# Performance work log

Measured on AMD Instinct MI355X. Metric: run time of the kernel, lower is better.

## Reference

```python
"""One inference step of a hybrid decoder trunk (DEPTH layers, here 1) serving a prompt group and a sample group with shared weights.

Each layer: RMSNorm -> one combined input projection whose columns are partitioned among
  (A) native sparse attention (NSA): compressed-block, top-k selected-block (gathered) and sliding-window branches,
      each with its own K/V projection, combined by per-head sigmoid gates, T5 relative-position bias on all logits;
  (B) HGRN2 gated linear recurrence with state expansion (per-token exact, evaluated in chunks);
  each branch widened with a SiLU gate path, projected to D_MODEL, merged by per-channel sigmoid gates,
  one output projection, residual add. One final RMSNorm.

Inputs:
  x_prompt (BATCH, SEQ, D_MODEL), x_sample (DEC_BATCH, DEC_SEQ, D_MODEL)
  cache_cmp_k / cache_cmp_v / cache_sel_k / cache_sel_v : (DEPTH, N_POOL, PAGE_SIZE, NSA_KV, NSA_HD), paged full K/V rows
  state_win_k / state_win_v : (DEPTH, DEC_BATCH, WIN_BUF, NSA_KV, NSA_HD), WIN_BUF = min(WINDOW, PAST_LEN)
  state_hgrn : (DEPTH, DEC_BATCH, HG_HEADS, HG_DK, HG_DV)
  page_table : (DEC_BATCH, N_PAGES) int32, N_PAGES = PAST_LEN // PAGE_SIZE
Output tuple:
  (y_prompt (BATCH, SEQ, D_MODEL), y_sample (DEC_BATCH, DEC_SEQ, D_MODEL),
   p_cmp_k, p_cmp_v, p_sel_k, p_sel_v : (DEPTH, BATCH, SEQ, NSA_KV, NSA_HD) new K/V rows of the prompt,
   p_win_k, p_win_v : (DEPTH, BATCH, min(WINDOW, SEQ), NSA_KV, NSA_HD) window buffers left by the prompt,
   p_hgrn : (DEPTH, BATCH, HG_HEADS, HG_DK, HG_DV) final recurrent state of the prompt,
   s_cmp_k, s_cmp_v, s_sel_k, s_sel_v : (DEPTH, DEC_BATCH, DEC_SEQ, NSA_KV, NSA_HD) new K/V rows of the sample tokens,
   s_win_k, s_win_v : (DEPTH, DEC_BATCH, WIN_BUF, NSA_KV, NSA_HD) updated window buffers,
   s_hgrn : (DEPTH, DEC_BATCH, HG_HEADS, HG_DK, HG_DV) updated recurrent state)
"""
import math
import jax, jax.numpy as jnp
from jax import lax
import numpy as np

D_MODEL = 1024
BATCH = 8
SEQ = 2048
DEPTH = 1
DEC_BATCH = 128
DEC_SEQ = 4
PAST_LEN = 2048
PAGE_SIZE = 128

NSA_HEADS = 8
NSA_KV = 2
NSA_HD = 64
NSA_REP = NSA_HEADS // NSA_KV
CMP_LEN = 32
CMP_STRIDE = 16
CMP_HID = 64
SEL_BLOCK = 64
SEL_TOPN = 8
WINDOW = 512
Q_BLOCK = 128
HG_HEADS = 4
HG_DK = 128
HG_DV = 128
HG_CHUNK = 64
N_BUCKETS = 32
MAX_DIST = 128
EPS = 1e-6
NEG = -1e30
FORCED = 1e9

A_WIDTH = NSA_HEADS * NSA_HD
A_KV = NSA_KV * NSA_HD
B_WIDTH = HG_HEADS * HG_DV
B_KEY = HG_HEADS * HG_DK
SPLIT_SIZES = (A_WIDTH, 6 * A_KV, 3 * NSA_HEADS, A_WIDTH, B_KEY, B_KEY, B_WIDTH, B_WIDTH, D_MODEL, D_MODEL)
IN_COLS = sum(SPLIT_SIZES)


def rmsnorm(x, g):
    x32 = x.astype(jnp.float32)
    return x32 * lax.rsqrt(jnp.mean(x32 * x32, axis=-1, keepdims=True) + EPS) * g.astype(jnp.float32)


def t5_bucket(rel):
    n = jnp.maximum(rel, 0)
    exact = N_BUCKETS // 2
    nf = jnp.maximum(n, 1).astype(jnp.float32)
    large = exact + (jnp.log(nf / exact) / math.log(MAX_DIST / exact) * (N_BUCKETS - exact)).astype(jnp.int32)
    large = jnp.minimum(large, N_BUCKETS - 1)
    return jnp.where(n < exact, n, large)


def masked_softmax(s, mask):
    s = jnp.where(mask, s.astype(jnp.float32), NEG)
    p = jax.nn.softmax(s, axis=-1)
    return jnp.where(mask, p, 0.0)


def compress(kv, pos, w1, w2):
    B, L = kv.shape[:2]
    nc = (L - CMP_LEN) // CMP_STRIDE + 1
    idx = np.arange(nc)[:, None] * CMP_STRIDE + np.arange(CMP_LEN)[None, :]
    blk = kv[:, idx] + pos[:, None, :]
    blk = jnp.swapaxes(blk, 2, 3).reshape(B, nc, NSA_KV, CMP_LEN * NSA_HD)
    out = jax.nn.silu(blk @ w1) @ w2
    end = jnp.asarray(np.arange(nc) * CMP_STRIDE + CMP_LEN - 1, jnp.int32)
    return out, end


def cover_matrix(nc, nb):
    cs = np.arange(nc) * CMP_STRIDE
    ce = cs + CMP_LEN
    bs = np.arange(nb) * SEL_BLOCK
    be = bs + SEL_BLOCK
    ov = np.clip(np.minimum(ce[:, None], be[None, :]) - np.maximum(cs[:, None], bs[None, :]), 0, None) / CMP_STRIDE
    return jnp.asarray(ov, jnp.float32)


def nsa_context(kc, vc, ks, vs, pos_k, w1_k, w2_k, pos_v, w1_v, w2_v):
    B, L = kc.shape[:2]
    k_cmp, cend = compress(kc, pos_k, w1_k, w2_k)
    v_cmp, _ = compress(vc, pos_v, w1_v, w2_v)
    pad = (-L) % SEL_BLOCK
    nb = (L + pad) // SEL_BLOCK
    padw = ((0, 0), (0, pad), (0, 0), (0, 0))
    ks_blk = jnp.pad(ks, padw).reshape(B, nb, SEL_BLOCK, NSA_KV, NSA_HD)
    vs_blk = jnp.pad(vs, padw).reshape(B, nb, SEL_BLOCK, NSA_KV, NSA_HD)
    return (k_cmp, v_cmp, cend, cover_matrix(k_cmp.shape[1], nb), ks_blk, vs_blk)


def nsa_attend(q, gates, qpos, kc, vc, cmp_end, cover, ks_blk, vs_blk, kw, vw, kwpos, rel_bias):
    B, T = q.shape[:2]
    qg = q.reshape(B, T, NSA_KV, NSA_REP, NSA_HD).transpose(0, 2, 3, 1, 4) * (NSA_HD ** -0.5)
    table = rel_bias.T.reshape(NSA_KV, NSA_REP, N_BUCKETS)
    sc = jnp.einsum('bgrtd,bngd->bgrtn', qg, kc) + table[:, :, t5_bucket(qpos[:, None] - cmp_end[None, :])]
    pc = masked_softmax(sc, cmp_end[None, :] <= qpos[:, None])
    o_cmp = jnp.einsum('bgrtn,bngd->bgrtd', pc, vc)
    imp = jnp.einsum('bgrtn,nj->bgtj', pc, cover)
    nb = ks_blk.shape[1]
    j = jnp.arange(nb)[None, :]
    cur = (qpos // SEL_BLOCK)[:, None]
    valid = j * SEL_BLOCK <= qpos[:, None]
    forced = (j == 0) | (j == cur) | (j == cur - 1)
    score = jnp.where(valid, jnp.where(forced, FORCED, imp), -1.0)
    _, idx = lax.top_k(score, min(SEL_TOPN, nb))
    n_sel = idx.shape[-1]
    sel_ok = idx * SEL_BLOCK <= qpos[None, None, :, None]
    b_ix = jnp.arange(B)[:, None, None, None]
    g_ix = jnp.arange(NSA_KV)[None, :, None, None]
    ksg = ks_blk.transpose(0, 3, 1, 2, 4)[b_ix, g_ix, idx]
    vsg = vs_blk.transpose(0, 3, 1, 2, 4)[b_ix, g_ix, idx]
    kpos = idx[..., None] * SEL_BLOCK + jnp.arange(SEL_BLOCK)
    ms = (kpos <= qpos[None, None, :, None, None]) & sel_ok[..., None]
    bk = t5_bucket(qpos[None, None, :, None, None] - kpos)
    bias_s = table[jnp.arange(NSA_KV).reshape(1, NSA_KV, 1, 1, 1, 1),
                   jnp.arange(NSA_REP).reshape(1, 1, NSA_REP, 1, 1, 1), bk[:, :, None]]
    ss = jnp.einsum('bgrtd,bgtnsd->bgrtns', qg, ksg) + bias_s
    nk = n_sel * SEL_BLOCK
    ps = masked_softmax(ss.reshape(B, NSA_KV, NSA_REP, T, nk), ms.reshape(B, NSA_KV, 1, T, nk))
    o_sel = jnp.einsum('bgrtk,bgtkd->bgrtd', ps, vsg.reshape(B, NSA_KV, T, nk, NSA_HD))
    rel_w = qpos[:, None] - kwpos[None, :]
    mw = (rel_w >= 0) & (rel_w < WINDOW) & (kwpos[None, :] >= 0)
    sw = jnp.einsum('bgrtd,blgd->bgrtl', qg, kw) + table[:, :, t5_bucket(rel_w)]
    o_win = jnp.einsum('bgrtl,blgd->bgrtd', masked_softmax(sw, mw), vw)
    g = jax.nn.sigmoid(gates.astype(jnp.float32)).reshape(B, T, 3, NSA_KV, NSA_REP).transpose(2, 0, 3, 4, 1)[..., None]
    o = g[0] * o_cmp + g[1] * o_sel + g[2] * o_win
    return o.transpose(0, 3, 1, 2, 4).reshape(B, T, A_WIDTH)


def hgrn2_scan(q, k, v, g, S0):
    B, T, H, _ = q.shape
    C = math.gcd(T, HG_CHUNK)
    nC = T // C
    def to_chunks(a):
        return a.reshape(B, nC, C, H, a.shape[-1]).transpose(1, 0, 3, 2, 4)
    tri = jnp.tril(jnp.ones((C, C), bool))[:, :, None]
    def step(S, xs):
        qc, kc, vc, gc = xs
        G = jnp.cumsum(gc, axis=2)
        o_inter = jnp.einsum('bhtd,bhde->bhte', qc * jnp.exp(G), S)
        D = jnp.where(tri, G[:, :, :, None, :] - G[:, :, None, :, :], -jnp.inf)
        A = jnp.einsum('bhtd,bhtsd,bhsd->bhts', qc, jnp.exp(D), kc)
        o = o_inter + jnp.einsum('bhts,bhse->bhte', A, vc)
        Gl = G[:, :, -1, :]
        S = jnp.exp(Gl)[..., None] * S + jnp.einsum('bhsd,bhse->bhde', kc * jnp.exp(Gl[:, :, None, :] - G), vc)
        return S, o
    S, o = lax.scan(step, S0, (to_chunks(q), to_chunks(k), to_chunks(v), to_chunks(g)))
    return o.transpose(1, 0, 3, 2, 4).reshape(B, T, H, -1), S


def hgrn2_branch(qB, fB, iB, zB, S0, lb, norm_g):
    B, T, _ = qB.shape
    shp = (B, T, HG_HEADS, HG_DK)
    lbh = lb.reshape(HG_HEADS, HG_DK)
    f = lbh + (1.0 - lbh) * jax.nn.sigmoid(fB.astype(jnp.float32).reshape(shp))
    o, S = hgrn2_scan(qB.astype(jnp.float32).reshape(shp), 1.0 - f,
                      iB.astype(jnp.float32).reshape(B, T, HG_HEADS, HG_DV), jnp.log(f), S0)
    o = o * lax.rsqrt(jnp.mean(o * o, axis=-1, keepdims=True) + EPS)
    return o.reshape(B, T, B_WIDTH) * norm_g * jax.nn.silu(zB), S


def project_inputs(x, norm_g, w_in):
    offs = np.cumsum(SPLIT_SIZES)[:-1].tolist()
    return jnp.split(rmsnorm(x, norm_g) @ w_in, offs, axis=-1)


def merge_out(x, oA, oB, mA, mB, w_ba, w_bb, w_out):
    y = jax.nn.sigmoid(mA) * (oA @ w_ba) + jax.nn.sigmoid(mB) * (oB @ w_bb)
    return x + y @ w_out


def layer_prompt(x, norm_g, w_in, pos_k, w1_k, w2_k, pos_v, w1_v, w2_v, rel_bias, lb, hg_norm_g, w_ba, w_bb, w_out):
    B, T, _ = x.shape
    qA, kvA, gA, zA, qB, fB, iB, zB, mA, mB = project_inputs(x, norm_g, w_in)
    q = qA.reshape(B, T, NSA_HEADS, NSA_HD)
    kc, vc, ks, vs, kw, vw = [a.reshape(B, T, NSA_KV, NSA_HD) for a in jnp.split(kvA, 6, axis=-1)]
    ctx = nsa_context(kc, vc, ks, vs, pos_k, w1_k, w2_k, pos_v, w1_v, w2_v)
    padw = ((0, 0), (WINDOW, 0), (0, 0), (0, 0))
    kw_pad = jnp.pad(kw, padw)
    vw_pad = jnp.pad(vw, padw)
    nq = T // Q_BLOCK
    qb = jnp.swapaxes(q.reshape(B, nq, Q_BLOCK, NSA_HEADS, NSA_HD), 0, 1)
    gb = jnp.swapaxes(gA.reshape(B, nq, Q_BLOCK, 3 * NSA_HEADS), 0, 1)
    def one_block(args):
        q_i, g_i, b = args
        start = b * Q_BLOCK
        qpos = start + jnp.arange(Q_BLOCK)
        kwb = lax.dynamic_slice_in_dim(kw_pad, start, WINDOW + Q_BLOCK, axis=1)
        vwb = lax.dynamic_slice_in_dim(vw_pad, start, WINDOW + Q_BLOCK, axis=1)
        kwpos = start - WINDOW + jnp.arange(WINDOW + Q_BLOCK)
        return nsa_attend(q_i, g_i, qpos, *ctx, kwb, vwb, kwpos, rel_bias)
    oA = lax.map(one_block, (qb, gb, jnp.arange(nq)))
    oA = jnp.swapaxes(oA, 0, 1).reshape(B, T, A_WIDTH) * jax.nn.silu(zA)
    S0 = jnp.zeros((B, HG_HEADS, HG_DK, HG_DV), jnp.float32)
    oB, S = hgrn2_branch(qB, fB, iB, zB, S0, lb, hg_norm_g)
    h = merge_out(x, oA, oB, mA, mB, w_ba, w_bb, w_out)
    wb = min(WINDOW, T)
    return h, (kc, vc, ks, vs, kw[:, T - wb:], vw[:, T - wb:], S)


def layer_sample(x, ck, cv, sk, sv, wk, wv, S0, page_table, norm_g, w_in, pos_k, w1_k, w2_k, pos_v, w1_v, w2_v,
                 rel_bias, lb, hg_norm_g, w_ba, w_bb, w_out):
    B, T, _ = x.shape
    qA, kvA, gA, zA, qB, fB, iB, zB, mA, mB = project_inputs(x, norm_g, w_in)
    q = qA.reshape(B, T, NSA_HEADS, NSA_HD)
    kc, vc, ks, vs, kw, vw = [a.reshape(B, T, NSA_KV, NSA_HD) for a in jnp.split(kvA, 6, axis=-1)]
    def with_past(cache, new):
        past = cache[page_table].reshape(B, -1, NSA_KV, NSA_HD)
        return jnp.concatenate([past, new], axis=1)
    ctx = nsa_context(with_past(ck, kc), with_past(cv, vc), with_past(sk, ks), with_past(sv, vs),
                      pos_k, w1_k, w2_k, pos_v, w1_v, w2_v)
    wb = wk.shape[1]
    kw_all = jnp.concatenate([wk, kw], axis=1)
    vw_all = jnp.concatenate([wv, vw], axis=1)
    kwpos = PAST_LEN - wb + jnp.arange(wb + T)
    qpos = PAST_LEN + jnp.arange(T)
    oA = nsa_attend(q, gA, qpos, *ctx, kw_all, vw_all, kwpos, rel_bias) * jax.nn.silu(zA)
    oB, S = hgrn2_branch(qB, fB, iB, zB, S0.astype(jnp.float32), lb, hg_norm_g)
    h = merge_out(x, oA, oB, mA, mB, w_ba, w_bb, w_out)
    return h, (kc, vc, ks, vs, kw_all[:, T:], vw_all[:, T:], S)


def setup_inputs(seed: int = 0) -> dict:
    key = jax.random.key(seed)
    k = jax.random.split(key, 32)
    n_pages = PAST_LEN // PAGE_SIZE
    n_pool = (DEC_BATCH * n_pages * 5) // 4
    win_buf = min(WINDOW, PAST_LEN)
    def nrm(kk, shape, s):
        return jax.random.normal(kk, shape, jnp.float32) * s
    pshape = (DEPTH, n_pool, PAGE_SIZE, NSA_KV, NSA_HD)
    wshape = (DEPTH, DEC_BATCH, win_buf, NSA_KV, NSA_HD)
    page_table = jax.random.permutation(k[9], n_pool)[:DEC_BATCH * n_pages].reshape(DEC_BATCH, n_pages).astype(jnp.int32)
    return {
        'x_prompt': nrm(k[0], (BATCH, SEQ, D_MODEL), 1.0),
        'x_sample': nrm(k[1], (DEC_BATCH, DEC_SEQ, D_MODEL), 1.0),
        'cache_cmp_k': nrm(k[2], pshape, 1.0),
        'cache_cmp_v': nrm(k[3], pshape, 1.0),
        'cache_sel_k': nrm(k[4], pshape, 1.0),
        'cache_sel_v': nrm(k[5], pshape, 1.0),
        'state_win_k': nrm(k[6], wshape, 1.0),
        'state_win_v': nrm(k[7], wshape, 1.0),
        'state_hgrn': nrm(k[8], (DEPTH, DEC_BATCH, HG_HEADS, HG_DK, HG_DV), 1.0),
        'page_table': page_table,
        'norm_g': 1.0 + nrm(k[10], (DEPTH, D_MODEL), 0.02),
        'w_in': nrm(k[11], (DEPTH, D_MODEL, IN_COLS), D_MODEL ** -0.5),
        'cmp_pos_k': nrm(k[12], (DEPTH, CMP_LEN, NSA_HD), 0.5),
        'cmp_w1_k': nrm(k[13], (DEPTH, CMP_LEN * NSA_HD, CMP_HID), (CMP_LEN * NSA_HD) ** -0.5),
        'cmp_w2_k': nrm(k[14], (DEPTH, CMP_HID, NSA_HD), 1.5 * CMP_HID ** -0.5),
        'cmp_pos_v': nrm(k[15], (DEPTH, CMP_LEN, NSA_HD), 0.5),
        'cmp_w1_v': nrm(k[16], (DEPTH, CMP_LEN * NSA_HD, CMP_HID), (CMP_LEN * NSA_HD) ** -0.5),
        'cmp_w2_v': nrm(k[17], (DEPTH, CMP_HID, NSA_HD), 1.5 * CMP_HID ** -0.5),
        'rel_bias': nrm(k[18], (N_BUCKETS, NSA_HEADS), 0.5),
        'hg_lower': nrm(k[19], (DEPTH + 1, B_KEY), 1.0),
        'hg_norm_g': 1.0 + nrm(k[20], (DEPTH, B_WIDTH), 0.02),
        'w_branch_a': nrm(k[21], (DEPTH, A_WIDTH, D_MODEL), A_WIDTH ** -0.5),
        'w_branch_b': nrm(k[22], (DEPTH, B_WIDTH, D_MODEL), B_WIDTH ** -0.5),
        'w_out': nrm(k[23], (DEPTH, D_MODEL, D_MODEL), D_MODEL ** -0.5),
        'final_g': 1.0 + nrm(k[24], (D_MODEL,), 0.02),
    }


def reference(x_prompt, x_sample, cache_cmp_k, cache_cmp_v, cache_sel_k, cache_sel_v, state_win_k, state_win_v,
              state_hgrn, page_table, norm_g, w_in, cmp_pos_k, cmp_w1_k, cmp_w2_k, cmp_pos_v, cmp_w1_v, cmp_w2_v,
              rel_bias, hg_lower, hg_norm_g, w_branch_a, w_branch_b, w_out, final_g):
    lower = jnp.cumsum(jax.nn.softmax(hg_lower.astype(jnp.float32), axis=0), axis=0)
    hp, hs = x_prompt, x_sample
    p_list, s_list = [], []
    for l in range(DEPTH):
        hp, st_p = layer_prompt(hp, norm_g[l], w_in[l], cmp_pos_k[l], cmp_w1_k[l], cmp_w2_k[l], cmp_pos_v[l],
                                cmp_w1_v[l], cmp_w2_v[l], rel_bias, lower[l], hg_norm_g[l],
                                w_branch_a[l], w_branch_b[l], w_out[l])
        hs, st_s = layer_sample(hs, cache_cmp_k[l], cache_cmp_v[l], cache_sel_k[l], cache_sel_v[l],
                                state_win_k[l], state_win_v[l], state_hgrn[l], page_table,
                                norm_g[l], w_in[l], cmp_pos_k[l], cmp_w1_k[l], cmp_w2_k[l], cmp_pos_v[l],
                                cmp_w1_v[l], cmp_w2_v[l], rel_bias, lower[l], hg_norm_g[l],
                                w_branch_a[l], w_branch_b[l], w_out[l])
        p_list.append(st_p)
        s_list.append(st_s)
    p_cmp_k, p_cmp_v, p_sel_k, p_sel_v, p_win_k, p_win_v, p_hgrn = [jnp.stack(s, axis=0) for s in zip(*p_list)]
    s_cmp_k, s_cmp_v, s_sel_k, s_sel_v, s_win_k, s_win_v, s_hgrn = [jnp.stack(s, axis=0) for s in zip(*s_list)]
    y_prompt = rmsnorm(hp, final_g).astype(x_prompt.dtype)
    y_sample = rmsnorm(hs, final_g).astype(x_sample.dtype)
    return (y_prompt, y_sample, p_cmp_k, p_cmp_v, p_sel_k, p_sel_v, p_win_k, p_win_v, p_hgrn,
            s_cmp_k, s_cmp_v, s_sel_k, s_sel_v, s_win_k, s_win_v, s_hgrn)
```

## Files before the change

kernel.hip:

```cpp
#include <hip/hip_runtime.h>
#include <hip/hip_cooperative_groups.h>
#include <cstdio>
namespace cg = cooperative_groups;

#define DI __device__ __forceinline__
typedef unsigned short u16;
typedef __attribute__((ext_vector_type(8))) short bf16x8;
typedef __attribute__((ext_vector_type(4))) short s16x4;
typedef __attribute__((ext_vector_type(16))) float f32x16;
typedef __attribute__((ext_vector_type(4))) float f32x4;
typedef __attribute__((ext_vector_type(2))) float f32x2;
typedef __attribute__((ext_vector_type(2))) __bf16 bf16x2v;
#define MFMA32(a, b, c) __builtin_amdgcn_mfma_f32_32x32x16_bf16((a), (b), (c), 0, 0, 0)
#define MFMA16(a, b, c) __builtin_amdgcn_mfma_f32_16x16x32_bf16((a), (b), (c), 0, 0, 0)

constexpr int D_MODEL = 1024, BATCH = 8, SEQ = 2048, DEC_BATCH = 128, DEC_SEQ = 4, PAST = 2048;
constexpr int NTP = BATCH * SEQ;
constexpr int NTS = DEC_BATCH * DEC_SEQ;
constexpr int NT = NTP + NTS;
constexpr int IN_COLS = 5912, NPAD = 6016;
constexpr int NSEQ = BATCH + DEC_BATCH;

constexpr size_t O_YP = 0;
constexpr size_t O_YS = O_YP + (size_t)NTP * 1024;
constexpr size_t O_PCK = O_YS + (size_t)NTS * 1024;
constexpr size_t O_PWK = O_PCK + 4 * (size_t)NTP * 128;
constexpr size_t O_PHG = O_PWK + 2 * (size_t)BATCH * 512 * 128;
constexpr size_t O_SCK = O_PHG + (size_t)BATCH * 4 * 128 * 128;
constexpr size_t O_SWK = O_SCK + 4 * (size_t)NTS * 128;
constexpr size_t O_SHG = O_SWK + 2 * (size_t)DEC_BATCH * 512 * 128;
constexpr size_t O_END = O_SHG + (size_t)DEC_BATCH * 4 * 128 * 128;

constexpr size_t al256(size_t x) { return (x + 255) & ~(size_t)255; }
constexpr size_t W_WINT = 0;
constexpr size_t W_WBAT = al256(W_WINT + (size_t)NPAD * 1024 * 2);
constexpr size_t W_WBBT = al256(W_WBAT + (size_t)1024 * 512 * 2);
constexpr size_t W_WOUTT = al256(W_WBBT + (size_t)1024 * 512 * 2);
constexpr size_t W_W1T = al256(W_WOUTT + (size_t)1024 * 1024 * 2);
constexpr size_t W_C1 = al256(W_W1T + (size_t)2 * 128 * 1024 * 2);
constexpr size_t W_XN = al256(W_C1 + 2 * 64 * 4);
constexpr size_t W_Q = al256(W_XN + (size_t)NT * 1024 * 2);
constexpr size_t W_KV = al256(W_Q + (size_t)NT * 512 * 2);
constexpr size_t W_VST = al256(W_KV + (size_t)6 * NT * 128 * 2);
constexpr size_t W_VWT = al256(W_VST + (size_t)8 * 2 * 64 * 2048 * 2);
constexpr size_t W_GATE = al256(W_VWT + (size_t)8 * 2 * 64 * 2048 * 2);
constexpr size_t W_ZA = al256(W_GATE + (size_t)NT * 24 * 4);
constexpr size_t W_QB = al256(W_ZA + (size_t)NT * 512 * 2);
constexpr size_t W_KB = al256(W_QB + (size_t)NT * 512 * 2);
constexpr size_t W_GB = al256(W_KB + (size_t)NT * 512 * 2);
constexpr size_t W_VB = al256(W_GB + (size_t)NT * 512 * 4);
constexpr size_t W_ZB = al256(W_VB + (size_t)NT * 512 * 2);
constexpr size_t W_SA = al256(W_ZB + (size_t)NT * 512 * 2);
constexpr size_t W_SB = al256(W_SA + (size_t)NT * 1024 * 2);
constexpr size_t W_KCMP = al256(W_SB + (size_t)NT * 1024 * 2);
constexpr size_t W_VCMP = al256(W_KCMP + (size_t)NSEQ * 2 * 128 * 64 * 2);
constexpr size_t W_VCMPT = al256(W_VCMP + (size_t)NSEQ * 2 * 128 * 64 * 2);
constexpr size_t W_OA = al256(W_VCMPT + (size_t)8 * 2 * 64 * 128 * 2);
constexpr size_t W_OB = al256(W_OA + (size_t)NT * 512 * 2);
constexpr size_t W_Y = al256(W_OB + (size_t)NT * 512 * 2);
constexpr size_t W_SS = al256(W_Y + (size_t)NT * 1024 * 2);
constexpr size_t W_ORAW = al256(W_SS + (size_t)NT * 16 * 4);
constexpr size_t W_OSS = al256(W_ORAW + (size_t)NTP * 512 * 4);
constexpr size_t W_QG = al256(W_OSS + (size_t)NTP * 8 * 4);
constexpr size_t W_DST = al256(W_QG + (size_t)NTP * 512 * 2);
constexpr size_t W_DEC = al256(W_DST + (size_t)1024 * 128 * 128 * 4);
constexpr size_t W_SPT = al256(W_DEC + (size_t)1024 * 128 * 4);
constexpr size_t W_BAR = al256(W_SPT + (size_t)1024 * 128 * 128 * 2);
constexpr size_t W_END = al256(W_BAR + 3456 * 4);

struct Params {
  const float* x_prompt; const float* x_sample;
  const float* cck; const float* ccv; const float* csk; const float* csv;
  const float* swk; const float* swv; const float* shg; const int* pt;
  const float* norm_g; const float* w_in;
  const float* pos_k; const float* w1_k; const float* w2_k;
  const float* pos_v; const float* w1_v; const float* w2_v;
  const float* rel_bias; const float* hg_lower; const float* hg_norm_g;
  const float* w_ba; const float* w_bb; const float* w_out; const float* final_g;
  float* out; char* ws;
};

DI unsigned pk2(float a, float b) { f32x2 v = {a, b}; bf16x2v r = __builtin_convertvector(v, bf16x2v); return __builtin_bit_cast(unsigned, r); }
DI u16 f2bf(float a) { return (u16)(pk2(a, 0.f) & 0xffffu); }
DI float bf2f(u16 v) { return __uint_as_float(((unsigned)v) << 16); }
DI float bflo(unsigned v) { return __uint_as_float(v << 16); }
DI float bfhi(unsigned v) { return __uint_as_float(v & 0xffff0000u); }
constexpr float LOG2E = 1.4426950408889634f;
DI float sigmoidf_(float x) { return 1.f / (1.f + __expf(-x)); }
DI float siluf_(float x) { return x / (1.f + __expf(-x)); }
DI int otid() { int t = threadIdx.x & 255; asm volatile("" : "+v"(t)); return t; }
DI int otid512() { int t = threadIdx.x; asm volatile("" : "+v"(t)); return t; }
DI int crow(int reg, int h) { return (reg & 3) + 8 * (reg >> 2) + 4 * h; }
DI float wave_sum(float v) {
#pragma unroll
  for (int o = 32; o >= 1; o >>= 1) v += __shfl_xor(v, o);
  return v;
}
DI float wave_max(float v) {
#pragma unroll
  for (int o = 32; o >= 1; o >>= 1) v = fmaxf(v, __shfl_xor(v, o));
  return v;
}

__device__ const unsigned char T5B[128] = {
  0,1,2,3,4,5,6,7,8,9,10,11,12,13,14,15,
  16,16,16,17,17,18,18,18,19,19,19,20,20,20,20,21,
  21,21,21,22,22,22,22,22,23,23,23,23,23,23,24,24,
  24,24,24,24,25,25,25,25,25,25,25,26,26,26,26,26,
  26,26,26,27,27,27,27,27,27,27,27,27,27,28,28,28,
  28,28,28,28,28,28,28,29,29,29,29,29,29,29,29,29,
  29,29,29,30,30,30,30,30,30,30,30,30,30,30,30,30,
  30,31,31,31,31,31,31,31,31,31,31,31,31,31,31,31};

DI void transpose_tile(const float* __restrict__ src, int ldsrc, int K, int N, int k0, int n0,
                       u16* __restrict__ dst, int lddst, int dst_row_off, int dst_k0, int winperm, float* tl) {
  const int tid = otid();
  __syncthreads();
  {
    const int n = tid & 63, kb = tid >> 6;
#pragma unroll
    for (int i = 0; i < 16; ++i) {
      const int kk = kb + 4 * i;
      float v = 0.f;
      if (n0 + n < N && k0 + kk < K) v = src[(size_t)(k0 + kk) * ldsrc + n0 + n];
      tl[kk * 65 + n] = v;
    }
  }
  __syncthreads();
  {
    const int k = (tid & 31) * 2, nb = tid >> 5;
#pragma unroll
    for (int i = 0; i < 8; ++i) {
      const int nn = nb + 8 * i;
      int n = n0 + nn;
      if (n < N) {
        if (winperm) n = (n < 1280) ? n : ((n < 1304) ? (5888 + n - 1280) : (n - 24));
        const unsigned v = pk2(tl[k * 65 + nn], tl[(k + 1) * 65 + nn]);
        *(unsigned*)(dst + (size_t)(dst_row_off + n) * lddst + dst_k0 + k) = v;
      }
    }
  }
}

constexpr int P0_WIN = 16 * 93;
constexpr int P0_WBA = 8 * 16, P0_WBB = 8 * 16, P0_WOUT = 16 * 16, P0_W1 = 32 * 2;
constexpr int P0_TR = P0_WIN + P0_WBA + P0_WBB + P0_WOUT + P0_W1;
constexpr int P0_C1 = 2;
constexpr int P0_NORM = NT / 4;
constexpr int P0_WCP = 2 * DEC_BATCH;
constexpr int P0_PAD = NPAD - IN_COLS;
constexpr int P0_TOTAL = P0_TR + P0_C1 + P0_NORM + P0_WCP + P0_PAD;

DI void phase0_item(const Params& p, int it, char* lds) {
  const int tid = otid(), lane = tid & 63, wave = tid >> 6;
  float* tl = (float*)lds;
  if (it < P0_TR) {
    if (it < P0_WIN) {
      const int kt = it / 93, nt = it % 93;
      transpose_tile(p.w_in, IN_COLS, 1024, IN_COLS, kt * 64, nt * 64, (u16*)(p.ws + W_WINT), 1024, 0, kt * 64, 1, tl);
      return;
    }
    it -= P0_WIN;
    if (it < P0_WBA) { const int kt = it / 16, nt = it % 16;
      transpose_tile(p.w_ba, 1024, 512, 1024, kt * 64, nt * 64, (u16*)(p.ws + W_WBAT), 512, 0, kt * 64, 0, tl); return; }
    it -= P0_WBA;
    if (it < P0_WBB) { const int kt = it / 16, nt = it % 16;
      transpose_tile(p.w_bb, 1024, 512, 1024, kt * 64, nt * 64, (u16*)(p.ws + W_WBBT), 512, 0, kt * 64, 0, tl); return; }
    it -= P0_WBB;
    if (it < P0_WOUT) { const int kt = it / 16, nt = it % 16;
      transpose_tile(p.w_out, 1024, 1024, 1024, kt * 64, nt * 64, (u16*)(p.ws + W_WOUTT), 1024, 0, kt * 64, 0, tl); return; }
    it -= P0_WOUT;
    { const int kv = it >> 5, kt = it & 31;
      const float* w1 = kv ? p.w1_v : p.w1_k;
      transpose_tile(w1, 64, 2048, 64, kt * 64, 0, (u16*)(p.ws + W_W1T) + (size_t)kv * 128 * 1024, 1024,
                     (kt >= 16) ? 64 : 0, (kt & 15) * 64, 0, tl); return; }
  }
  it -= P0_TR;
  if (it < P0_C1) {
    const float* pos = it ? p.pos_v : p.pos_k; const float* w1 = it ? p.w1_v : p.w1_k;
    const int j = tid & 63, part = tid >> 6;
    float s = 0.f;
    for (int i = part * 512; i < part * 512 + 512; ++i) s += pos[i] * w1[(size_t)i * 64 + j];
    __syncthreads();
    tl[part * 64 + j] = s;
    __syncthreads();
    if (tid < 64) ((float*)(p.ws + W_C1))[it * 64 + tid] = tl[tid] + tl[64 + tid] + tl[128 + tid] + tl[192 + tid];
    return;
  }
  it -= P0_C1;
  if (it < P0_NORM) {
    const int row = it * 4 + wave;
    const float* x = (row < NTP) ? (p.x_prompt + (size_t)row * 1024) : (p.x_sample + (size_t)(row - NTP) * 1024);
    float4 v[4]; float ss = 0.f;
#pragma unroll
    for (int i = 0; i < 4; ++i) { v[i] = *(const float4*)(x + (i * 64 + lane) * 4); ss += v[i].x * v[i].x + v[i].y * v[i].y + v[i].z * v[i].z + v[i].w * v[i].w; }
    ss = wave_sum(ss);
    const float rs = rsqrtf(ss * (1.f / 1024.f) + 1e-6f);
    u16* xn = (u16*)(p.ws + W_XN) + (size_t)row * 1024;
#pragma unroll
    for (int i = 0; i < 4; ++i) {
      const float4 g = *(const float4*)(p.norm_g + (i * 64 + lane) * 4);
      uint2 o; o.x = pk2(v[i].x * rs * g.x, v[i].y * rs * g.y); o.y = pk2(v[i].z * rs * g.z, v[i].w * rs * g.w);
      *(uint2*)(xn + (i * 64 + lane) * 4) = o;
    }
    return;
  }
  it -= P0_NORM;
  if (it < P0_WCP) {
    const int kv = it / DEC_BATCH, b = it % DEC_BATCH;
    const float4* src = (const float4*)((kv ? p.swv : p.swk) + ((size_t)b * 512 + 4) * 128);
    float4* dst = (float4*)(p.out + O_SWK + (size_t)kv * DEC_BATCH * 512 * 128 + (size_t)b * 512 * 128);
    for (int i = tid; i < 508 * 32; i += 256) dst[i] = src[i];
    return;
  }
  it -= P0_WCP;
  { u16* d = (u16*)(p.ws + W_WINT) + (size_t)(IN_COLS + it) * 1024; *(uint2*)(d + tid * 4) = make_uint2(0u, 0u); }
}

constexpr int GST = 72;
struct LoadBf16 {
  const u16* base; int ld;
  DI uint4 load(int row, int ch, int kt) const { return *(const uint4*)(base + (size_t)row * ld + kt * 64 + ch * 8); }
};
struct LoadCellBf16 {
  const u16* base;
  DI uint4 load(int row, int ch, int kt) const { return *(const uint4*)(base + (size_t)(row * 16 + kt) * 128 + ch * 8); }
};
struct LoadCellPage {
  const float* cache; const int* pt; int g;
  DI uint4 load(int row, int ch, int kt) const {
    const int pos = row * 16 + kt; const int page = pt[pos >> 7];
    const float* s = cache + (((size_t)page * 128 + (pos & 127)) * 2 + g) * 64 + ch * 8;
    const float4 a = *(const float4*)s, b = *(const float4*)(s + 4);
    uint4 r; r.x = pk2(a.x, a.y); r.y = pk2(a.z, a.w); r.z = pk2(b.x, b.y); r.w = pk2(b.z, b.w); return r;
  }
};

template <int NI, class AL, class BL>
DI void gemm_main(f32x16 (&acc)[2][NI], const AL& al, const BL& bl, int nkt, char* lds) {
  u16* sA = (u16*)lds; u16* sB = sA + 128 * GST;
  const int tid = otid(), lane = tid & 63, wave = tid >> 6, wm = wave >> 1, wn = wave & 1;
  const int lrow = tid >> 3, lch = tid & 7, r = lane & 31, h = lane >> 5;
  uint4 ra[4], rb[2 * NI];
#pragma unroll
  for (int i = 0; i < 4; ++i) ra[i] = al.load(lrow + 32 * i, lch, 0);
#pragma unroll
  for (int i = 0; i < 2 * NI; ++i) rb[i] = bl.load(lrow + 32 * i, lch, 0);
  for (int kt = 0; kt < nkt; ++kt) {
    __syncthreads();
#pragma unroll
    for (int i = 0; i < 4; ++i) *(uint4*)(sA + (lrow + 32 * i) * GST + lch * 8) = ra[i];
#pragma unroll
    for (int i = 0; i < 2 * NI; ++i) *(uint4*)(sB + (lrow + 32 * i) * GST + lch * 8) = rb[i];
    __syncthreads();
    if (kt + 1 < nkt) {
#pragma unroll
      for (int i = 0; i < 4; ++i) ra[i] = al.load(lrow + 32 * i, lch, kt + 1);
#pragma unroll
      for (int i = 0; i < 2 * NI; ++i) rb[i] = bl.load(lrow + 32 * i, lch, kt + 1);
    }
#pragma unroll
    for (int s = 0; s < 4; ++s) {
      bf16x8 a[2], bb[NI];
#pragma unroll
      for (int mi = 0; mi < 2; ++mi) a[mi] = *(const bf16x8*)(sA + (wm * 64 + mi * 32 + r) * GST + s * 16 + 8 * h);
#pragma unroll
      for (int ni = 0; ni < NI; ++ni) bb[ni] = *(const bf16x8*)(sB + (wn * 32 * NI + ni * 32 + r) * GST + s * 16 + 8 * h);
#pragma unroll
      for (int mi = 0; mi < 2; ++mi)
#pragma unroll
        for (int ni = 0; ni < NI; ++ni) acc[mi][ni] = MFMA32(a[mi], bb[ni], acc[mi][ni]);
    }
  }
}

typedef __attribute__((address_space(1))) const unsigned gptr_t;
typedef __attribute__((address_space(3))) unsigned lptr_t;
template <int NI>
DI void gemm_glds(f32x16 (&acc)[2][NI], const u16* A, int lda, const u16* B, int ldb, int nkt, char* lds) {
  const int tid = otid(), lane = tid & 63, wave = tid >> 6, wm = wave >> 1, wn = wave & 1;
  const int r = lane & 31, h = lane >> 5;
  const int lr = (wave << 3) + (lane >> 3);
  const int lc = (lane & 7) ^ ((lane >> 3) & 7) ^ (wave & 1);
  const u16* ga = A + (size_t)lr * lda + lc * 8;
  const u16* gb = B + (size_t)lr * ldb + lc * 8;
  const int sw = (lane & 7) ^ ((lane >> 3) & 1);
  constexpr int STAGE = 16384 + 8192 * NI;
#define GLDS_ISSUE(buf, kt_) do { \
    char* sa_ = lds + (buf) * STAGE + tid * 16; \
    _Pragma("unroll") for (int i_ = 0; i_ < 4; ++i_) \
      __builtin_amdgcn_global_load_lds((gptr_t*)(ga + (size_t)(32 * i_) * lda + (kt_) * 64), (lptr_t*)(sa_ + i_ * 4096), 16, 0, 0); \
    _Pragma("unroll") for (int i_ = 0; i_ < 2 * NI; ++i_) \
      __builtin_amdgcn_global_load_lds((gptr_t*)(gb + (size_t)(32 * i_) * ldb + (kt_) * 64), (lptr_t*)(sa_ + 16384 + i_ * 4096), 16, 0, 0); \
  } while (0)
  __syncthreads();
  GLDS_ISSUE(0, 0);
#pragma unroll 1
  for (int kt = 0; kt < nkt; ++kt) {
    asm volatile("s_waitcnt vmcnt(0)" ::: "memory");
    __syncthreads();
    if (kt + 1 < nkt) GLDS_ISSUE((kt + 1) & 1, kt + 1);
    const char* sA = lds + (kt & 1) * STAGE; const char* sB = sA + 16384;
#pragma unroll
    for (int s = 0; s < 4; ++s) {
      const int co = ((2 * s + h) ^ sw) << 4;
      bf16x8 a[2], bb[NI];
#pragma unroll
      for (int mi = 0; mi < 2; ++mi) a[mi] = *(const bf16x8*)(sA + (wm * 64 + mi * 32 + r) * 128 + co);
#pragma unroll
      for (int ni = 0; ni < NI; ++ni) bb[ni] = *(const bf16x8*)(sB + (wn * 32 * NI + ni * 32 + r) * 128 + co);
#pragma unroll
      for (int mi = 0; mi < 2; ++mi)
#pragma unroll
        for (int ni = 0; ni < NI; ++ni) acc[mi][ni] = MFMA32(a[mi], bb[ni], acc[mi][ni]);
    }
  }
#undef GLDS_ISSUE
  __syncthreads();
}
template <int NI>
DI void zero_acc(f32x16 (&acc)[2][NI]) {
#pragma unroll
  for (int a = 0; a < 2; ++a)
#pragma unroll
    for (int b = 0; b < NI; ++b)
#pragma unroll
      for (int i = 0; i < 16; ++i) acc[a][b][i] = 0.f;
}

constexpr int G1_MT = NT / 128, G1_NT = NPAD / 128;
constexpr int P1_GEMM = G1_MT * G1_NT;
constexpr int P1_CMP = DEC_BATCH * 2 * 2;
constexpr int P1_TOTAL = P1_CMP + P1_GEMM;

DI void proj_tile(const Params& p, int tm, int tn, char* lds, bool store_ok) {
  f32x16 acc[2][2]; zero_acc<2>(acc);
  gemm_glds<2>(acc, (const u16*)(p.ws + W_XN) + (size_t)tm * 128 * 1024, 1024, (const u16*)(p.ws + W_WINT) + (size_t)tn * 128 * 1024, 1024, 16, lds);
  const int tid = otid(), lane = tid & 63, wave = tid >> 6, wm = wave >> 1, wn = wave & 1, r = lane & 31, h = lane >> 5;
  const bool samp = tm >= 128;
  if (!store_ok) return;
#pragma unroll
  for (int mi = 0; mi < 2; ++mi)
#pragma unroll
    for (int ni = 0; ni < 2; ++ni) {
      const int c = wn * 64 + ni * 32 + r;
      const int row0 = tm * 128 + wm * 64 + mi * 32;
      if (tn < 4) {
        u16* d = (u16*)(p.ws + W_Q) + tn * 128 + c;
#pragma unroll
        for (int i = 0; i < 16; ++i) d[(size_t)(row0 + crow(i, h)) * 512] = f2bf(acc[mi][ni][i] * (0.125f * LOG2E));
      } else if (tn < 10) {
        const int kvg = tn - 4;
        u16* d = (u16*)(p.ws + W_KV) + (size_t)kvg * NT * 128 + c;
#pragma unroll
        for (int i = 0; i < 16; ++i) {
          const int row = row0 + crow(i, h); const float v = acc[mi][ni][i];
          d[(size_t)row * 128] = f2bf(v);
          if (!samp) {
            if (kvg < 4) p.out[O_PCK + (size_t)kvg * NTP * 128 + (size_t)row * 128 + c] = v;
            else { const int t = row & 2047, b = row >> 11;
              if (t >= 1536) p.out[O_PWK + (size_t)(kvg - 4) * BATCH * 512 * 128 + ((size_t)b * 512 + t - 1536) * 128 + c] = v; }
          } else {
            const int srow = row - NTP;
            if (kvg < 4) p.out[O_SCK + (size_t)kvg * NTS * 128 + (size_t)srow * 128 + c] = v;
            else p.out[O_SWK + (size_t)(kvg - 4) * DEC_BATCH * 512 * 128 + ((size_t)(srow >> 2) * 512 + 508 + (srow & 3)) * 128 + c] = v;
          }
        }
        if (!samp && (kvg == 3 || kvg == 5)) {
          u16* vt = (u16*)(p.ws + (kvg == 3 ? W_VST : W_VWT));
          const int b = row0 >> 11, t0 = row0 & 2047, g = c >> 6, dd = c & 63;
          u16* drow = vt + ((size_t)(b * 2 + g) * 64 + dd) * 2048 + t0;
#pragma unroll
          for (int q = 0; q < 4; ++q) {
            uint2 o; o.x = pk2(acc[mi][ni][4 * q], acc[mi][ni][4 * q + 1]); o.y = pk2(acc[mi][ni][4 * q + 2], acc[mi][ni][4 * q + 3]);
            *(uint2*)(drow + 8 * q + 4 * h) = o;
          }
        }
      } else if (tn < 14 || (tn >= 26 && tn < 30)) {
        const bool isA = tn < 14; const int cc = (isA ? tn - 10 : tn - 26) * 128 + c;
        u16* d = (u16*)(p.ws + (isA ? W_ZA : W_ZB)) + cc;
#pragma unroll
        for (int i = 0; i < 16; ++i) d[(size_t)(row0 + crow(i, h)) * 512] = f2bf(siluf_(acc[mi][ni][i]));
      } else if (tn < 18 || (tn >= 22 && tn < 26)) {
        const bool isQ = tn < 18; const int cc = (isQ ? tn - 14 : tn - 22) * 128 + c;
        u16* d = (u16*)(p.ws + (isQ ? W_QB : W_VB)) + cc;
#pragma unroll
        for (int i = 0; i < 16; ++i) d[(size_t)(row0 + crow(i, h)) * 512] = f2bf(acc[mi][ni][i]);
      } else if (tn < 22) {
        const int cc = (tn - 18) * 128 + c;
        const float a0 = p.hg_lower[cc], a1 = p.hg_lower[512 + cc];
        const float lb = 1.f / (1.f + __expf(a1 - a0));
        u16* dk = (u16*)(p.ws + W_KB) + cc; float* dg = (float*)(p.ws + W_GB) + cc;
#pragma unroll
        for (int i = 0; i < 16; ++i) {
          const size_t row = row0 + crow(i, h);
          const float sg = sigmoidf_(acc[mi][ni][i]);
          const float f = lb + (1.f - lb) * sg;
          dg[row * 512] = __logf(f);
          dk[row * 512] = f2bf((1.f - lb) * (1.f - sg));
        }
      } else if (tn < 46) {
        const bool isA = tn < 38; const int cc = (isA ? tn - 30 : tn - 38) * 128 + c;
        u16* d = (u16*)(p.ws + (isA ? W_SA : W_SB)) + cc;
#pragma unroll
        for (int i = 0; i < 16; ++i) d[(size_t)(row0 + crow(i, h)) * 1024] = f2bf(sigmoidf_(acc[mi][ni][i]));
      } else {
        if (c < 24) {
          float* d = (float*)(p.ws + W_GATE) + c;
#pragma unroll
          for (int i = 0; i < 16; ++i) d[(size_t)(row0 + crow(i, h)) * 24] = sigmoidf_(acc[mi][ni][i]);
        }
      }
    }
}

template <class AL>
DI void comp_tile(const Params& p, const AL& al, int seq, int g, int kv, char* lds) {
  f32x16 acc[2][2]; zero_acc<2>(acc);
  LoadBf16 bl{(const u16*)(p.ws + W_W1T) + (size_t)kv * 128 * 1024, 1024};
  gemm_main<2>(acc, al, bl, 16, lds);
  const int tid = otid(), lane = tid & 63, wave = tid >> 6, wm = wave >> 1, wn = wave & 1, r = lane & 31, h = lane >> 5;
  float* T = (float*)lds;
  float* w2s = T + 128 * 65;
  const float* c1 = (const float*)(p.ws + W_C1) + kv * 64;
  const float* w2 = kv ? p.w2_v : p.w2_k;
  __syncthreads();
  for (int i = tid; i < 4096; i += 256) w2s[i] = w2[i];
  if (wn == 1) {
#pragma unroll
    for (int mi = 0; mi < 2; ++mi)
#pragma unroll
      for (int ni = 0; ni < 2; ++ni)
#pragma unroll
        for (int i = 0; i < 16; ++i) T[(wm * 64 + mi * 32 + crow(i, h)) * 65 + ni * 32 + r] = acc[mi][ni][i];
  }
  __syncthreads();
  if (wn == 0) {
#pragma unroll
    for (int mi = 0; mi < 2; ++mi)
#pragma unroll
      for (int ni = 0; ni < 2; ++ni)
#pragma unroll
        for (int i = 0; i < 16; ++i) {
          const int n = wm * 64 + mi * 32 + crow(i, h), j = ni * 32 + r;
          float hv = 0.f;
          if (n < 127) hv = siluf_(acc[mi][ni][i] + T[(n + 1) * 65 + j] + c1[j]);
          acc[mi][ni][i] = hv;
        }
  }
  __syncthreads();
  if (wn == 0) {
#pragma unroll
    for (int mi = 0; mi < 2; ++mi)
#pragma unroll
      for (int ni = 0; ni < 2; ++ni)
#pragma unroll
        for (int i = 0; i < 16; ++i) T[(wm * 64 + mi * 32 + crow(i, h)) * 65 + ni * 32 + r] = acc[mi][ni][i];
  }
  __syncthreads();
  {
    const int n = tid >> 1, eh = tid & 1;
    float o[32];
#pragma unroll
    for (int e = 0; e < 32; ++e) o[e] = 0.f;
#pragma unroll 2
    for (int j = 0; j < 64; ++j) {
      const float hv = T[n * 65 + j];
#pragma unroll
      for (int e = 0; e < 32; ++e) o[e] += hv * w2s[j * 64 + eh * 32 + e];
    }
    u16* dst = (u16*)(p.ws + (kv ? W_VCMP : W_KCMP)) + ((size_t)(seq * 2 + g) * 128 + n) * 64 + eh * 32;
#pragma unroll
    for (int e = 0; e < 32; e += 2) *(unsigned*)(dst + e) = pk2(o[e], o[e + 1]);
    if (kv == 1 && seq < BATCH) {
      u16* dt = (u16*)(p.ws + W_VCMPT) + ((size_t)(seq * 2 + g) * 64 + eh * 32) * 128 + n;
#pragma unroll
      for (int e = 0; e < 32; ++e) dt[(size_t)e * 128] = f2bf(o[e]);
    }
  }
  __syncthreads();
}

DI void phase1_item(const Params& p, int it, char* lds) {
  if (it < P1_CMP) {
    const int kv = it & 1, g = (it >> 1) & 1, b = it >> 2;
    LoadCellPage al{kv ? p.ccv : p.cck, p.pt + b * 16, g};
    comp_tile(p, al, BATCH + b, g, kv, lds);
    return;
  }
  it -= P1_CMP;
  const int tm = it / G1_NT, tn = it % G1_NT;
  proj_tile(p, tm, tn, lds, true);
}


DI void hgrn_sample_item(const Params& p, int it, char* lds) {
  const int b = it >> 2, h = it & 3, tid = otid(), lane = tid & 63, wave = tid >> 6;
  float* sf = (float*)lds; float* sk = sf + 512; float* sq = sk + 512; float* sv = sq + 512; float* so = sv + 512;
  __syncthreads();
  for (int i = tid; i < 512; i += 256) {
    const int t = i >> 7, c = i & 127; const size_t off = (size_t)(NTP + b * 4 + t) * 512 + h * 128 + c;
    sf[i] = __expf(((const float*)(p.ws + W_GB))[off]);
    sk[i] = bf2f(((const u16*)(p.ws + W_KB))[off]);
    sq[i] = bf2f(((const u16*)(p.ws + W_QB))[off]);
    sv[i] = bf2f(((const u16*)(p.ws + W_VB))[off]);
  }
  __syncthreads();
  const int e = tid & 127, dh = tid >> 7;
  const float* S0 = p.shg + (size_t)(b * 4 + h) * 128 * 128;
  float* S1 = p.out + O_SHG + (size_t)(b * 4 + h) * 128 * 128;
  const float v0 = sv[e], v1 = sv[128 + e], v2 = sv[256 + e], v3 = sv[384 + e];
  float o0 = 0.f, o1 = 0.f, o2 = 0.f, o3 = 0.f;
#pragma unroll 4
  for (int d = dh * 64; d < dh * 64 + 64; ++d) {
    float st = S0[(size_t)d * 128 + e];
    st = sf[d] * st + sk[d] * v0;             o0 += sq[d] * st;
    st = sf[128 + d] * st + sk[128 + d] * v1; o1 += sq[128 + d] * st;
    st = sf[256 + d] * st + sk[256 + d] * v2; o2 += sq[256 + d] * st;
    st = sf[384 + d] * st + sk[384 + d] * v3; o3 += sq[384 + d] * st;
    S1[(size_t)d * 128 + e] = st;
  }
  so[(dh * 4 + 0) * 128 + e] = o0; so[(dh * 4 + 1) * 128 + e] = o1; so[(dh * 4 + 2) * 128 + e] = o2; so[(dh * 4 + 3) * 128 + e] = o3;
  __syncthreads();
  {
    const int t = wave; const size_t row = (size_t)(NTP + b * 4 + t);
    const float a0 = so[t * 128 + lane] + so[(4 + t) * 128 + lane];
    const float a1 = so[t * 128 + 64 + lane] + so[(4 + t) * 128 + 64 + lane];
    const float ss = wave_sum(a0 * a0 + a1 * a1);
    const float rs = rsqrtf(ss * (1.f / 128.f) + 1e-6f);
    const u16* zb = (const u16*)(p.ws + W_ZB) + row * 512 + h * 128; u16* ob = (u16*)(p.ws + W_OB) + row * 512 + h * 128;
    ob[lane] = f2bf(a0 * rs * p.hg_norm_g[h * 128 + lane] * bf2f(zb[lane]));
    ob[64 + lane] = f2bf(a1 * rs * p.hg_norm_g[h * 128 + 64 + lane] * bf2f(zb[64 + lane]));
  }
}

typedef __attribute__((address_space(3))) s16x4 lds_s16x4;
DI s16x4 tr_read(const u16* ptr) { return __builtin_amdgcn_ds_read_tr16_b64_v4i16((lds_s16x4*)ptr); }
DI bf16x8 cat8(s16x4 lo, s16x4 hi) { return __builtin_shufflevector(lo, hi, 0, 1, 2, 3, 4, 5, 6, 7); }
constexpr int HST = 136;

DI void hgrn_h1_item(const Params& p, int it, char* lds) {
  const int c = it & 31, h = (it >> 5) & 3, b = it >> 7;
  const int tid = otid(), lane = tid & 63, w = __builtin_amdgcn_readfirstlane(tid >> 6), half = tid >> 7;
  const int c16 = lane & 15, hq = lane >> 4, tq = c16 >> 2, tp = c16 & 3;
  const int d = tid & 127, col = h * 128 + d;
  u16* Qe = (u16*)lds; u16* Ke = Qe + 64 * HST; u16* Vv = Ke + 64 * HST; u16* Am = Vv + 64 * HST;
  float* Rr = (float*)(Am + 64 * 72); float* G63 = Rr + 128;
  const u16* qB = (const u16*)(p.ws + W_QB); const u16* kB = (const u16*)(p.ws + W_KB); const u16* vB = (const u16*)(p.ws + W_VB);
  const float* gB = (const float*)(p.ws + W_GB);
  const size_t tok0 = (size_t)b * 2048 + c * 64;
  __syncthreads();
  float G[32];
  {
    float run = 0.f;
#pragma unroll
    for (int i = 0; i < 32; ++i) { run += gB[(tok0 + half * 32 + i) * 512 + col]; G[i] = run; }
    if (half == 0) Rr[d] = run;
  }
#pragma unroll
  for (int i = 0; i < 4; ++i) {
    const int idx = tid + 256 * i, s_ = idx >> 4, cc = idx & 15;
    *(uint4*)(Vv + s_ * HST + cc * 8) = *(const uint4*)(vB + (tok0 + s_) * 512 + h * 128 + cc * 8);
  }
  __syncthreads();
  {
    const float R = Rr[d];
    const float base = half ? R : 0.f;
    u16* qg = (u16*)(p.ws + W_QG);
#pragma unroll
    for (int i = 0; i < 32; ++i) {
      const int t = half * 32 + i;
      const float gt = base + G[i];
      const float q = bf2f(qB[(tok0 + t) * 512 + col]), k = bf2f(kB[(tok0 + t) * 512 + col]);
      const float dq = fminf(fmaxf(gt - R, -80.f), 80.f);
      Qe[t * HST + d] = f2bf(q * __expf(dq));
      Ke[t * HST + d] = f2bf(k * __expf(-dq));
      qg[(tok0 + t) * 512 + col] = f2bf(q * __expf(gt));
    }
    if (half == 1) G63[d] = base + G[31];
  }
  __syncthreads();
  for (int j = 0; j <= w; ++j) {
    f32x4 x = f32x4{0.f, 0.f, 0.f, 0.f};
#pragma unroll
    for (int ks = 0; ks < 4; ++ks) {
      const bf16x8 a = *(const bf16x8*)(Qe + (16 * w + c16) * HST + ks * 32 + 8 * hq);
      const bf16x8 bb = *(const bf16x8*)(Ke + (16 * j + c16) * HST + ks * 32 + 8 * hq);
      x = MFMA16(a, bb, x);
    }
#pragma unroll
    for (int r = 0; r < 4; ++r) {
      const bool ok = (j < w) || (c16 <= 4 * hq + r);
      Am[(16 * w + 4 * hq + r) * 72 + 16 * j + c16] = f2bf(ok ? x[r] : 0.f);
    }
  }
  if ((w & 1) == 0) {
#pragma unroll
    for (int r = 0; r < 4; ++r) Am[(16 * w + 4 * hq + r) * 72 + 16 * (w + 1) + c16] = 0;
  }
  __syncthreads();
  bf16x8 vf[2][2];
#pragma unroll
  for (int ks = 0; ks < 2; ++ks)
#pragma unroll
    for (int et = 0; et < 2; ++et) {
      const u16* base = Vv + (32 * ks + 8 * hq + tq) * HST + 32 * w + 16 * et + 4 * tp;
      vf[ks][et] = cat8(tr_read(base), tr_read(base + 4 * HST));
    }
  {
    f32x4 o[4][2];
#pragma unroll
    for (int tt = 0; tt < 4; ++tt)
#pragma unroll
      for (int et = 0; et < 2; ++et) o[tt][et] = f32x4{0.f, 0.f, 0.f, 0.f};
#pragma unroll
    for (int tt = 0; tt < 4; ++tt)
#pragma unroll
      for (int ks = 0; ks <= (tt >> 1); ++ks) {
        const bf16x8 a = *(const bf16x8*)(Am + (16 * tt + c16) * 72 + 32 * ks + 8 * hq);
#pragma unroll
        for (int et = 0; et < 2; ++et) o[tt][et] = MFMA16(a, vf[ks][et], o[tt][et]);
      }
    float* oraw = (float*)(p.ws + W_ORAW);
#pragma unroll
    for (int tt = 0; tt < 4; ++tt)
#pragma unroll
      for (int et = 0; et < 2; ++et)
#pragma unroll
        for (int r = 0; r < 4; ++r) oraw[(tok0 + 16 * tt + 4 * hq + r) * 512 + h * 128 + 32 * w + 16 * et + c16] = o[tt][et][r];
  }
  float* dst = (float*)(p.ws + W_DST) + (size_t)it * 128 * 128;
#pragma unroll
  for (int dt = 0; dt < 8; ++dt) {
    bf16x8 kt[2];
#pragma unroll
    for (int ks = 0; ks < 2; ++ks) {
      const u16* base = Ke + (32 * ks + 8 * hq + tq) * HST + 16 * dt + 4 * tp;
      kt[ks] = cat8(tr_read(base), tr_read(base + 4 * HST));
    }
    f32x4 sc2;
#pragma unroll
    for (int r = 0; r < 4; ++r) sc2[r] = __expf(G63[16 * dt + 4 * hq + r] - Rr[16 * dt + 4 * hq + r]);
#pragma unroll
    for (int et = 0; et < 2; ++et) {
      f32x4 dd = f32x4{0.f, 0.f, 0.f, 0.f};
      dd = MFMA16(kt[0], vf[0][et], dd); dd = MFMA16(kt[1], vf[1][et], dd);
      *(float4*)(dst + (size_t)(32 * w + 16 * et + c16) * 128 + 16 * dt + 4 * hq) = make_float4(dd[0] * sc2[0], dd[1] * sc2[1], dd[2] * sc2[2], dd[3] * sc2[3]);
    }
  }
  if (tid < 128) ((float*)(p.ws + W_DEC))[(size_t)it * 128 + tid] = __expf(G63[tid]);
}

constexpr int H2_ITEMS = 8 * 4 * 128 * 32 / 256;
DI void hgrn_h2_item(const Params& p, int it) {
  const int gt = it * 256 + otid(), bh = gt >> 12, e = (gt >> 5) & 127, dq = gt & 31;
  const float* dst = (const float*)(p.ws + W_DST); const float* dec = (const float*)(p.ws + W_DEC); u16* spt = (u16*)(p.ws + W_SPT);
  float4 s = make_float4(0.f, 0.f, 0.f, 0.f);
#pragma unroll 4
  for (int c = 0; c < 32; ++c) {
    const size_t idx = ((size_t)(bh * 32 + c) * 128 + e) * 128 + dq * 4;
    const float4 d4 = *(const float4*)(dst + idx);
    const float4 k4 = *(const float4*)(dec + (size_t)(bh * 32 + c) * 128 + dq * 4);
    *(uint2*)(spt + idx) = make_uint2(pk2(s.x, s.y), pk2(s.z, s.w));
    s.x = k4.x * s.x + d4.x; s.y = k4.y * s.y + d4.y; s.z = k4.z * s.z + d4.z; s.w = k4.w * s.w + d4.w;
  }
  float* So = p.out + O_PHG + (size_t)bh * 128 * 128;
  So[(size_t)(dq * 4 + 0) * 128 + e] = s.x; So[(size_t)(dq * 4 + 1) * 128 + e] = s.y;
  So[(size_t)(dq * 4 + 2) * 128 + e] = s.z; So[(size_t)(dq * 4 + 3) * 128 + e] = s.w;
}

DI void hgrn_h3_item(const Params& p, int it) {
  const int c = it & 31, h = (it >> 5) & 3, b = it >> 7;
  const int tid = otid(), lane = tid & 63, w = tid >> 6, c16 = lane & 15, hq = lane >> 4;
  const size_t tok0 = (size_t)b * 2048 + c * 64 + 16 * w;
  const u16* qg = (const u16*)(p.ws + W_QG) + (tok0 + c16) * 512 + h * 128 + 8 * hq;
  bf16x8 af[4];
#pragma unroll
  for (int ks = 0; ks < 4; ++ks) af[ks] = *(const bf16x8*)(qg + 32 * ks);
  const float* oraw = (const float*)(p.ws + W_ORAW) + (tok0 + 4 * hq) * 512 + h * 128 + c16;
  const u16* spt = (const u16*)(p.ws + W_SPT) + ((size_t)it * 128 + c16) * 128 + 8 * hq;
  f32x4 acc[8];
#pragma unroll
  for (int et = 0; et < 8; ++et) {
#pragma unroll
    for (int r = 0; r < 4; ++r) acc[et][r] = oraw[(size_t)r * 512 + 16 * et];
#pragma unroll
    for (int ks = 0; ks < 4; ++ks) {
      const bf16x8 bfr = *(const bf16x8*)(spt + (size_t)(16 * et) * 128 + 32 * ks);
      acc[et] = MFMA16(af[ks], bfr, acc[et]);
    }
  }
  const u16* zb = (const u16*)(p.ws + W_ZB) + (tok0 + 4 * hq) * 512 + h * 128 + c16;
  u16* ob = (u16*)(p.ws + W_OB) + (tok0 + 4 * hq) * 512 + h * 128 + c16;
#pragma unroll
  for (int r = 0; r < 4; ++r) {
    float v = 0.f;
#pragma unroll
    for (int et = 0; et < 8; ++et) v += acc[et][r] * acc[et][r];
    v += __shfl_xor(v, 1); v += __shfl_xor(v, 2); v += __shfl_xor(v, 4); v += __shfl_xor(v, 8);
    const float rs = rsqrtf(v * (1.f / 128.f) + 1e-6f);
#pragma unroll
    for (int et = 0; et < 8; ++et)
      ob[(size_t)r * 512 + 16 * et] = f2bf(acc[et][r] * rs * p.hg_norm_g[h * 128 + 16 * et + c16] * bf2f(zb[(size_t)r * 512 + 16 * et]));
  }
}

typedef __attribute__((address_space(3))) const float lds_cf;
template <int NR>
DI void sa_scores(const float* qrows_, const float4 (&kk)[16], float (&sc)[NR]) {
  lds_cf* qrows = (lds_cf*)qrows_; asm volatile("" : "+v"(qrows));
#pragma unroll
  for (int r = 0; r < NR; ++r) {
    float a0 = 0.f, a1 = 0.f;
#pragma unroll
    for (int dq = 0; dq < 16; dq += 2) {
      const f32x4 q0 = *(const __attribute__((address_space(3))) f32x4*)(qrows + r * 64 + dq * 4), q1 = *(const __attribute__((address_space(3))) f32x4*)(qrows + r * 64 + dq * 4 + 4);
      a0 += q0[0] * kk[dq].x + q0[1] * kk[dq].y + q0[2] * kk[dq].z + q0[3] * kk[dq].w;
      a1 += q1[0] * kk[dq + 1].x + q1[1] * kk[dq + 1].y + q1[2] * kk[dq + 1].z + q1[3] * kk[dq + 1].w;
    }
    sc[r] = a0 + a1;
    asm volatile("" : "+v"(sc[r]) :: "memory");
  }
}
DI void sa_load_f32(const float* rowp, bool ok, float4 (&kk)[16]) {
#pragma unroll
  for (int i = 0; i < 16; ++i) kk[i] = ok ? ((const float4*)rowp)[i] : make_float4(0.f, 0.f, 0.f, 0.f);
}
template <int NR>
DI void sa_softmax(float* P, int nk, int row, int sub) {
  float m = -3.0e38f;
  for (int k = sub; k < nk; k += 16) m = fmaxf(m, P[k * NR + row]);
  m = fmaxf(m, __shfl_xor(m, 1)); m = fmaxf(m, __shfl_xor(m, 2)); m = fmaxf(m, __shfl_xor(m, 4)); m = fmaxf(m, __shfl_xor(m, 8));
  float l = 0.f;
  for (int k = sub; k < nk; k += 16) { const float sv = P[k * NR + row]; const float pv = (sv > -1.0e38f) ? __builtin_amdgcn_exp2f(sv - m) : 0.f; P[k * NR + row] = pv; l += pv; }
  l += __shfl_xor(l, 1); l += __shfl_xor(l, 2); l += __shfl_xor(l, 4); l += __shfl_xor(l, 8);
  const float inv = (l > 0.f) ? 1.f / l : 0.f;
  for (int k = sub; k < nk; k += 16) P[k * NR + row] *= inv;
}

DI void sample_attn_item(const Params& p, int it, char* lds) {
  const int b = it >> 1, g = it & 1, tid = otid(), lane = tid & 63, w = __builtin_amdgcn_readfirstlane(tid >> 6);
  float* qs = (float*)lds;
  float* Sc = qs + 1024;
  float* obuf = Sc + 9216;
  float* ofin = obuf + 4096;
  float* imp = ofin + 1024;
  int* sel = (int*)(imp + 4 * 33);
  float* btab = (float*)(sel + 32);
  int* pts = (int*)(btab + 4 * 129);
  __syncthreads();
  if (tid < 16) pts[tid] = p.pt[b * 16 + tid];
  for (int i = tid; i < 1024; i += 256) { const int row = i >> 6, dd = i & 63, t = row >> 2, r = row & 3;
    qs[i] = bf2f(((const u16*)(p.ws + W_Q))[(size_t)(NTP + b * 4 + t) * 512 + (g * 4 + r) * 64 + dd]); }
  for (int i = tid; i < 4 * 129; i += 256) { const int r = i / 129, rel = i % 129; const int bk = rel < 128 ? T5B[rel] : 31; btab[i] = p.rel_bias[bk * 8 + g * 4 + r] * LOG2E; }
  __syncthreads();
  const int seq = BATCH + b;
  const float* gate = (const float*)(p.ws + W_GATE) + (size_t)(NTP + b * 4) * 24;
  const int srow = tid >> 4, ssub = tid & 15;
  if (w < 2) {
    const int n = 64 * w + lane; const bool okn = n < 127;
    float4 kk[16];
    const uint4* kp = (const uint4*)((const u16*)(p.ws + W_KCMP) + ((size_t)(seq * 2 + g) * 128 + n) * 64);
#pragma unroll
    for (int i = 0; i < 8; ++i) { const uint4 u = kp[i]; kk[2 * i] = make_float4(bflo(u.x), bfhi(u.x), bflo(u.y), bfhi(u.y)); kk[2 * i + 1] = make_float4(bflo(u.z), bfhi(u.z), bflo(u.w), bfhi(u.w)); }
    float sc[16]; sa_scores<16>(qs, kk, sc);
#pragma unroll
    for (int r = 0; r < 16; ++r) { const int rel = PAST + (r >> 2) - (16 * n + 31); sc[r] = okn ? sc[r] + btab[(r & 3) * 129 + (rel < 128 ? rel : 128)] : -3.0e38f; }
#pragma unroll
    for (int r4 = 0; r4 < 4; ++r4) *(float4*)(Sc + n * 16 + 4 * r4) = make_float4(sc[4 * r4], sc[4 * r4 + 1], sc[4 * r4 + 2], sc[4 * r4 + 3]);
  }
  __syncthreads();
  sa_softmax<16>(Sc, 128, srow, ssub);
  __syncthreads();
  {
    float o[16];
#pragma unroll
    for (int r = 0; r < 16; ++r) o[r] = 0.f;
    const u16* vc = (const u16*)(p.ws + W_VCMP) + (size_t)(seq * 2 + g) * 128 * 64 + lane;
    float vv[32];
#pragma unroll
    for (int i = 0; i < 32; ++i) { const int n = 32 * w + i; vv[i] = (n < 127) ? bf2f(vc[(size_t)n * 64]) : 0.f; }
#pragma unroll
    for (int i = 0; i < 32; ++i) {
      const int n = 32 * w + i; const float v = vv[i];
#pragma unroll
      for (int r4 = 0; r4 < 4; ++r4) { const float4 p4 = *(const float4*)(Sc + n * 16 + 4 * r4); o[4 * r4] += p4.x * v; o[4 * r4 + 1] += p4.y * v; o[4 * r4 + 2] += p4.z * v; o[4 * r4 + 3] += p4.w * v; }
    }
#pragma unroll
    for (int r = 0; r < 16; ++r) obuf[(w * 16 + r) * 64 + lane] = o[r];
  }
  if (tid < 4 * 33) {
    const int t = tid / 33, j = tid % 33; float sm = 0.f;
    for (int u = -1; u <= 3; ++u) { const int n = 4 * j + u; if (n >= 0 && n < 127) { const float4 p4 = *(const float4*)(Sc + n * 16 + 4 * t); sm += (p4.x + p4.y + p4.z + p4.w) * ((u == -1 || u == 3) ? 1.f : 2.f); } }
    imp[tid] = sm;
  }
  __syncthreads();
  for (int i = tid; i < 1024; i += 256) { const int row = i >> 6; ofin[i] = gate[(row >> 2) * 24 + g * 4 + (row & 3)] * (obuf[i] + obuf[1024 + i] + obuf[2048 + i] + obuf[3072 + i]); }
  if (tid < 4) {
    const int t = tid; int* sl = sel + t * 8; sl[0] = 0; sl[1] = 31; sl[2] = 32;
    unsigned taken = 0u;
    for (int c = 0; c < 5; ++c) {
      float best = -1.f; int bi = 1;
      for (int j = 1; j <= 30; ++j) { const float v = imp[t * 33 + j]; if (!((taken >> j) & 1u) && v > best) { best = v; bi = j; } }
      taken |= 1u << bi; sl[3 + c] = bi;
    }
  }
  __syncthreads();
  {
    float* P = Sc + w * 2048;
    const int t = w; const int* sl = sel + t * 8;
    const float* fresh_k = p.out + O_SCK + 2 * (size_t)NTS * 128 + (size_t)(b * 4) * 128 + g * 64;
    const float* fresh_v = p.out + O_SCK + 3 * (size_t)NTS * 128 + (size_t)(b * 4) * 128 + g * 64;
    float4 kk[16], kn[16];
    { const int blk = sl[0]; const float* kbase; bool okk;
      if (blk < 32) { kbase = p.csk + (((size_t)pts[blk >> 1] * 128 + (blk & 1) * 64) * 2 + g) * 64; okk = true; } else { kbase = fresh_k; okk = lane < 4; }
      sa_load_f32(kbase + (size_t)(okk ? lane : 0) * 128, okk, kk); }
    for (int jj = 0; jj < 8; ++jj) {
      const int blk = sl[jj];
      if (jj < 7) {
        const int bn = sl[jj + 1]; const float* kbase; bool okn;
        if (bn < 32) { kbase = p.csk + (((size_t)pts[bn >> 1] * 128 + (bn & 1) * 64) * 2 + g) * 64; okn = true; } else { kbase = fresh_k; okn = lane < 4; }
        sa_load_f32(kbase + (size_t)(okn ? lane : 0) * 128, okn, kn);
      }
      const bool okk = (blk < 32) || (lane < 4);
      float sc[4]; sa_scores<4>(qs + 4 * t * 64, kk, sc);
      const int rel = PAST + t - (blk * 64 + lane);
      const bool ok = okk && rel >= 0;
      const int bi = rel < 0 ? 0 : (rel < 128 ? rel : 128);
      *(float4*)(P + (jj * 64 + lane) * 4) = make_float4(ok ? sc[0] + btab[bi] : -3.0e38f, ok ? sc[1] + btab[129 + bi] : -3.0e38f,
                                                        ok ? sc[2] + btab[258 + bi] : -3.0e38f, ok ? sc[3] + btab[387 + bi] : -3.0e38f);
#pragma unroll
      for (int i = 0; i < 16; ++i) kk[i] = kn[i];
    }
    __syncthreads();
    sa_softmax<4>(P, 512, lane >> 4, lane & 15);
    __syncthreads();
    float o[4] = {0.f, 0.f, 0.f, 0.f};
    for (int jj = 0; jj < 8; ++jj) {
      const int blk = sl[jj];
      const float* vbase; int ns;
      if (blk < 32) { vbase = p.csv + (((size_t)pts[blk >> 1] * 128 + (blk & 1) * 64) * 2 + g) * 64; ns = 64; }
      else { vbase = fresh_v; ns = 4; }
#pragma unroll 1
      for (int s0 = 0; s0 < ns; s0 += 32) {
        float vv[32];
#pragma unroll
        for (int i = 0; i < 32; ++i) vv[i] = (s0 + i < ns) ? vbase[(size_t)(s0 + i) * 128 + lane] : 0.f;
#pragma unroll
        for (int i = 0; i < 32; ++i) {
          const float4 p4 = *(const float4*)(P + (jj * 64 + s0 + i) * 4);
          o[0] += p4.x * vv[i]; o[1] += p4.y * vv[i]; o[2] += p4.z * vv[i]; o[3] += p4.w * vv[i];
        }
      }
    }
#pragma unroll
    for (int r = 0; r < 4; ++r) ofin[(4 * t + r) * 64 + lane] += gate[t * 24 + 8 + g * 4 + r] * o[r];
  }
  __syncthreads();
  {
    const float* fresh_k = p.out + O_SWK + ((size_t)b * 512 + 508) * 128 + g * 64;
    const float* fresh_v = p.out + O_SWK + (size_t)DEC_BATCH * 512 * 128 + ((size_t)b * 512 + 508) * 128 + g * 64;
    for (int j = w; j < 9; j += 4) {
      const int key = j * 64 + lane; const bool okk = key < 516;
      const float* rowp = (key < 512) ? (p.swk + ((size_t)b * 512 + key) * 128 + g * 64) : (fresh_k + (size_t)(okk ? key - 512 : 0) * 128);
      float4 kk[16]; sa_load_f32(rowp, okk, kk);
      float sc[16]; sa_scores<16>(qs, kk, sc);
#pragma unroll
      for (int r = 0; r < 16; ++r) {
        const int rel = PAST + (r >> 2) - (PAST - 512 + key);
        const bool ok = okk && rel >= 0 && rel < 512;
        sc[r] = ok ? sc[r] + btab[(r & 3) * 129 + (rel < 128 ? rel : 128)] : -3.0e38f;
      }
#pragma unroll
      for (int r4 = 0; r4 < 4; ++r4) *(float4*)(Sc + key * 16 + 4 * r4) = make_float4(sc[4 * r4], sc[4 * r4 + 1], sc[4 * r4 + 2], sc[4 * r4 + 3]);
    }
    __syncthreads();
    sa_softmax<16>(Sc, 576, srow, ssub);
    __syncthreads();
    float o[16];
#pragma unroll
    for (int r = 0; r < 16; ++r) o[r] = 0.f;
    const float* vst = p.swv + (size_t)b * 512 * 128 + g * 64 + lane;
#pragma unroll 1
    for (int k0 = 129 * w; k0 < 129 * w + 129; k0 += 32) {
      float vv[32];
#pragma unroll
      for (int i = 0; i < 32; ++i) { const int key = k0 + i; vv[i] = (key >= 129 * w + 129 || key >= 516) ? 0.f : ((key < 512) ? vst[(size_t)key * 128] : fresh_v[(size_t)(key - 512) * 128 + lane]); }
#pragma unroll
      for (int i = 0; i < 32; ++i) {
        const int key = (k0 + i < 576) ? k0 + i : 575; const float v = (k0 + i < 129 * w + 129) ? vv[i] : 0.f;
#pragma unroll
        for (int r4 = 0; r4 < 4; ++r4) { const float4 p4 = *(const float4*)(Sc + key * 16 + 4 * r4); o[4 * r4] += p4.x * v; o[4 * r4 + 1] += p4.y * v; o[4 * r4 + 2] += p4.z * v; o[4 * r4 + 3] += p4.w * v; }
      }
    }
#pragma unroll
    for (int r = 0; r < 16; ++r) obuf[(w * 16 + r) * 64 + lane] = o[r];
  }
  __syncthreads();
  for (int i = tid; i < 1024; i += 256) {
    const int row = i >> 6, dd = i & 63, t = row >> 2, r = row & 3, hd = g * 4 + r; const size_t tok = (size_t)(NTP + b * 4 + t);
    const float o = ofin[i] + gate[t * 24 + 16 + hd] * (obuf[i] + obuf[1024 + i] + obuf[2048 + i] + obuf[3072 + i]);
    ((u16*)(p.ws + W_OA))[tok * 512 + hd * 64 + dd] = f2bf(o * bf2f(((const u16*)(p.ws + W_ZA))[tok * 512 + hd * 64 + dd]));
  }
  __syncthreads();
}

constexpr int P2_HP = BATCH * 4 * 32;
constexpr int P2_CMP = BATCH * 2 * 2;
constexpr int P2_SA = DEC_BATCH * 2;
constexpr int P2_HS = DEC_BATCH * 4;
constexpr int P2_TOTAL = P2_HP + P2_CMP + P2_SA + P2_HS;
DI void phase2_item(const Params& p, int it, char* lds) {
  if (it < P2_SA) { sample_attn_item(p, it, lds); return; }
  it -= P2_SA;
  if (it < P2_CMP) {
    const int kv = it & 1, g = (it >> 1) & 1, b = it >> 2;
    LoadCellBf16 al{(const u16*)(p.ws + W_KV) + (size_t)kv * NT * 128 + (size_t)b * 2048 * 128 + g * 64};
    comp_tile(p, al, b, g, kv, lds); return;
  }
  it -= P2_CMP;
  if (it < P2_HP) { hgrn_h1_item(p, it, lds); return; }
  it -= P2_HP;
  hgrn_sample_item(p, it, lds);
}

constexpr int AKS = 72, AVS = 68, ACS = 132;
DI bf16x8 pack8(const f32x16& x, int s2) {
  uint4 u; u.x = pk2(x[8 * s2], x[8 * s2 + 1]); u.y = pk2(x[8 * s2 + 2], x[8 * s2 + 3]);
  u.z = pk2(x[8 * s2 + 4], x[8 * s2 + 5]); u.w = pk2(x[8 * s2 + 6], x[8 * s2 + 7]);
  return __builtin_bit_cast(bf16x8, u);
}
DI void zero16(f32x16& x) {
#pragma unroll
  for (int i = 0; i < 16; ++i) x[i] = 0.f;
}

template <bool WIN, bool FAST>
DI void attn_tile(const u16* Kt, const u16* Vt, const float* brel_r, float cfar, const bf16x8 (&qf)[4], int qpos, int kpos0, bool lane_on,
                  float& m_run, float& l_run, f32x16 (&oacc)[2], int ql, int hh) {
  f32x16 sacc[2];
#pragma unroll
  for (int kt = 0; kt < 2; ++kt) {
    zero16(sacc[kt]);
#pragma unroll
    for (int ks = 0; ks < 4; ++ks) {
      const bf16x8 kf = *(const bf16x8*)(Kt + (32 * kt + ql) * AKS + 16 * ks + 8 * hh);
      sacc[kt] = MFMA32(kf, qf[ks], sacc[kt]);
    }
  }
  float mt = -1.0e30f;
  if (FAST) {
#pragma unroll
    for (int kt = 0; kt < 2; ++kt)
#pragma unroll
      for (int i = 0; i < 16; ++i) mt = fmaxf(mt, sacc[kt][i]);
    mt = lane_on ? mt + cfar : -1.0e30f;
  } else {
#pragma unroll
    for (int kt = 0; kt < 2; ++kt)
#pragma unroll
      for (int i = 0; i < 16; ++i) {
        const int rel = qpos - (kpos0 + 32 * kt + crow(i, hh));
        const bool ok = lane_on && rel >= 0 && (!WIN || rel < 512);
        const float sv = sacc[kt][i] + brel_r[rel < 0 ? 0 : (rel < 128 ? rel : 128)];
        sacc[kt][i] = ok ? sv : -1.0e30f;
        mt = fmaxf(mt, sacc[kt][i]);
      }
  }
  mt = fmaxf(mt, __shfl_xor(mt, 32));
  const float mn = fmaxf(m_run, mt);
  if (!__all(mn == m_run)) {
    const float alpha = __builtin_amdgcn_exp2f(m_run - mn);
    l_run *= alpha;
#pragma unroll
    for (int dt = 0; dt < 2; ++dt)
#pragma unroll
      for (int i = 0; i < 16; ++i) oacc[dt][i] *= alpha;
  }
  m_run = mn;
  float ls = 0.f;
  if (FAST) {
    const float dsh = lane_on ? cfar - mn : -1.0e30f;
#pragma unroll
    for (int kt = 0; kt < 2; ++kt)
#pragma unroll
      for (int i = 0; i < 16; ++i) { const float pv = __builtin_amdgcn_exp2f(sacc[kt][i] + dsh); sacc[kt][i] = pv; ls += pv; }
  } else {
#pragma unroll
    for (int kt = 0; kt < 2; ++kt)
#pragma unroll
      for (int i = 0; i < 16; ++i) {
        const float pv = (sacc[kt][i] > -1.0e29f) ? __builtin_amdgcn_exp2f(sacc[kt][i] - mn) : 0.f;
        sacc[kt][i] = pv; ls += pv;
      }
  }
  l_run += ls;
#pragma unroll
  for (int kt = 0; kt < 2; ++kt)
#pragma unroll
    for (int s2 = 0; s2 < 2; ++s2) {
      const bf16x8 pf = pack8(sacc[kt], s2);
#pragma unroll
      for (int dt = 0; dt < 2; ++dt) {
        const u16* vp = Vt + (32 * dt + ql) * AVS + 32 * kt + 16 * s2 + 4 * hh;
        const bf16x8 vf = cat8(*(const s16x4*)vp, *(const s16x4*)(vp + 8));
        oacc[dt] = MFMA32(vf, pf, oacc[dt]);
      }
    }
}

DI void attn_load_tile(u16* Kt, u16* Vt, const u16* ksrc  , const u16* vtsrc  ) {
  const int tid = otid512();
  {
    const int idx = tid, rw = idx >> 3, ch = idx & 7;
    *(uint4*)(Kt + rw * AKS + ch * 8) = *(const uint4*)(ksrc + (size_t)rw * 128 + ch * 8);
    const uint4 v = *(const uint4*)(vtsrc + (size_t)rw * 2048 + ch * 8);
    *(uint2*)(Vt + rw * AVS + ch * 8) = make_uint2(v.x, v.y);
    *(uint2*)(Vt + rw * AVS + ch * 8 + 4) = make_uint2(v.z, v.w);
  }
}

DI void prompt_attn_item(const Params& p, int it, char* lds) {
  const int qt = (it < 256) ? (31 - (it & 31)) : (it & 31), g = (it >> 5) & 1, b = (it >> 6) & 3 | ((it >> 8) << 2);
  const int t0 = qt * 64;
  const int tid = otid512(), lane = tid & 63, w = tid >> 6, ql = lane & 31, hh = lane >> 5, tl = ql >> 2, r = ql & 3;
  const int qpos = t0 + 8 * w + tl, head = g * 4 + r;
  const size_t tok = (size_t)b * 2048 + qpos;
  u16* Kt = (u16*)lds;
  u16* Vt = Kt + 128 * AKS;
  float* brel = (float*)(Vt + 64 * ACS);
  unsigned* wmask = (unsigned*)(brel + 4 * 129);
  const u16* Qb = (const u16*)(p.ws + W_Q);
  __syncthreads();
  for (int i = tid; i < 4 * 129; i += 512) { const int rr = i / 129, rel = i % 129; const int bk = rel < 128 ? T5B[rel] : 31; brel[i] = p.rel_bias[bk * 8 + g * 4 + rr] * LOG2E; }
  bf16x8 qf[4];
#pragma unroll
  for (int ks = 0; ks < 4; ++ks) qf[ks] = *(const bf16x8*)(Qb + tok * 512 + head * 64 + 16 * ks + 8 * hh);
  const float* gt = (const float*)(p.ws + W_GATE) + tok * 24;
  const float* brel_r = brel + r * 129;
  const float cfar = p.rel_bias[31 * 8 + head] * LOG2E;
  f32x16 of[2];
  unsigned selm;
  {
#pragma unroll
    for (int i = 0; i < 2; ++i) {
      const int idx = tid + 512 * i;
      { const int n = idx >> 3, ch = idx & 7;
        *(uint4*)(Kt + n * AKS + ch * 8) = *(const uint4*)((const u16*)(p.ws + W_KCMP) + ((size_t)(b * 2 + g) * 128 + n) * 64 + ch * 8); }
      { const int dd = idx >> 4, ch = idx & 15;
        const uint4 v = *(const uint4*)((const u16*)(p.ws + W_VCMPT) + ((size_t)(b * 2 + g) * 64 + dd) * 128 + ch * 8);
        *(uint2*)(Vt + dd * ACS + ch * 8) = make_uint2(v.x, v.y); *(uint2*)(Vt + dd * ACS + ch * 8 + 4) = make_uint2(v.z, v.w); }
    }
    __syncthreads();
    f32x16 sacc[4];
#pragma unroll
    for (int kt = 0; kt < 4; ++kt) {
      zero16(sacc[kt]);
#pragma unroll
      for (int ks = 0; ks < 4; ++ks) {
        const bf16x8 kf = *(const bf16x8*)(Kt + (32 * kt + ql) * AKS + 16 * ks + 8 * hh);
        sacc[kt] = MFMA32(kf, qf[ks], sacc[kt]);
      }
    }
    float mt = -1.0e30f;
#pragma unroll
    for (int kt = 0; kt < 4; ++kt)
#pragma unroll
      for (int i = 0; i < 16; ++i) {
        const int n = 32 * kt + crow(i, hh);
        const int rel = qpos - (16 * n + 31);
        const bool ok = rel >= 0 && n < 127;
        const float sv = sacc[kt][i] + brel_r[rel < 0 ? 0 : (rel < 128 ? rel : 128)];
        sacc[kt][i] = ok ? sv : -1.0e30f;
        mt = fmaxf(mt, sacc[kt][i]);
      }
    mt = fmaxf(mt, __shfl_xor(mt, 32));
    float ls = 0.f;
#pragma unroll
    for (int kt = 0; kt < 4; ++kt)
#pragma unroll
      for (int i = 0; i < 16; ++i) { const float pv = (sacc[kt][i] > -1.0e29f) ? __builtin_amdgcn_exp2f(sacc[kt][i] - mt) : 0.f; sacc[kt][i] = pv; ls += pv; }
    ls += __shfl_xor(ls, 32);
    const float inv = ls > 0.f ? 1.f / ls : 0.f;
#pragma unroll
    for (int kt = 0; kt < 4; ++kt)
#pragma unroll
      for (int i = 0; i < 16; ++i) sacc[kt][i] *= inv;
    f32x16 oc[2]; zero16(oc[0]); zero16(oc[1]);
#pragma unroll
    for (int kt = 0; kt < 4; ++kt)
#pragma unroll
      for (int s2 = 0; s2 < 2; ++s2) {
        const bf16x8 pf = pack8(sacc[kt], s2);
#pragma unroll
        for (int dt = 0; dt < 2; ++dt) {
          const u16* vp = Vt + (32 * dt + ql) * ACS + 32 * kt + 16 * s2 + 4 * hh;
          const bf16x8 vf = cat8(*(const s16x4*)vp, *(const s16x4*)(vp + 8));
          oc[dt] = MFMA32(vf, pf, oc[dt]);
        }
      }
    const float g0 = gt[head];
#pragma unroll
    for (int dt = 0; dt < 2; ++dt)
#pragma unroll
      for (int i = 0; i < 16; ++i) of[dt][i] = g0 * oc[dt][i];
    float im[16], cm[16];
#pragma unroll
    for (int kt = 0; kt < 4; ++kt)
#pragma unroll
      for (int q4 = 0; q4 < 4; ++q4) {
        const float p0 = sacc[kt][4 * q4], p1 = sacc[kt][4 * q4 + 1], p2 = sacc[kt][4 * q4 + 2], p3 = sacc[kt][4 * q4 + 3];
        im[4 * kt + q4] = 2.f * (p0 + p1 + p2) + p3; cm[4 * kt + q4] = p3;
      }
#pragma unroll
    for (int m = 0; m < 16; ++m) cm[m] = __shfl_xor(cm[m], 32);
#pragma unroll
    for (int m = 15; m >= 0; --m) im[m] += hh ? cm[m] : (m > 0 ? cm[m - 1] : 0.f);
#pragma unroll
    for (int m = 0; m < 16; ++m) { im[m] += __shfl_xor(im[m], 1); im[m] += __shfl_xor(im[m], 2); }
    float ev[16], od[16];
#pragma unroll
    for (int m = 0; m < 16; ++m) { const float ot = __shfl_xor(im[m], 32); ev[m] = hh ? ot : im[m]; od[m] = hh ? im[m] : ot; }
    const int cur = qpos >> 6;
    if (cur < 8) selm = (2u << cur) - 1u;
    else {
      selm = 1u | (1u << cur) | (1u << (cur - 1));
      for (int c = 0; c < 5; ++c) {
        float best = -1.f;
#pragma unroll
        for (int J = 0; J < 32; ++J) { const float v = (J <= cur && !((selm >> J) & 1u)) ? ((J & 1) ? od[J >> 1] : ev[J >> 1]) : -1.f; best = fmaxf(best, v); }
        int bi = 32;
#pragma unroll
        for (int J = 31; J >= 0; --J) { const float v = (J <= cur && !((selm >> J) & 1u)) ? ((J & 1) ? od[J >> 1] : ev[J >> 1]) : -1.f; if (v == best) bi = J; }
        if (best >= 0.f) selm |= 1u << bi;
      }
    }
    unsigned um = selm;
    um |= __shfl_xor(um, 4); um |= __shfl_xor(um, 8); um |= __shfl_xor(um, 16);
    if (lane == 0) wmask[w] = um;
  }
  __syncthreads();
  const unsigned un = wmask[0] | wmask[1] | wmask[2] | wmask[3] | wmask[4] | wmask[5] | wmask[6] | wmask[7];
  {
    const u16* ks = (const u16*)(p.ws + W_KV) + (size_t)2 * NT * 128 + (size_t)b * 2048 * 128 + g * 64;
    const u16* vts = (const u16*)(p.ws + W_VST) + (size_t)(b * 2 + g) * 64 * 2048;
    const u16* kw = (const u16*)(p.ws + W_KV) + (size_t)4 * NT * 128 + (size_t)b * 2048 * 128 + g * 64;
    const u16* vtw = (const u16*)(p.ws + W_VWT) + (size_t)(b * 2 + g) * 64 * 2048;
    const int rw = tid >> 3, ch = tid & 7;
    uint4 kreg, vreg;
#define ATT_PREFETCH(kb, vb, j_) do { kreg = *(const uint4*)((kb) + ((size_t)(j_) * 64 + rw) * 128 + ch * 8); vreg = *(const uint4*)((vb) + (size_t)rw * 2048 + (j_) * 64 + ch * 8); } while (0)
#define ATT_COMMIT() do { *(uint4*)(Kt + rw * AKS + ch * 8) = kreg; *(uint2*)(Vt + rw * AVS + ch * 8) = make_uint2(vreg.x, vreg.y); *(uint2*)(Vt + rw * AVS + ch * 8 + 4) = make_uint2(vreg.z, vreg.w); } while (0)
    const int jlo = (t0 >= 511) ? ((t0 - 511) >> 6) : 0, jhi = (t0 + 63) >> 6;
    {
      float m_run = -1.0e30f, l_run = 0.f; f32x16 oacc[2]; zero16(oacc[0]); zero16(oacc[1]);
      unsigned rem = un;
      int j = __builtin_ctz(rem); rem &= rem - 1u;
      ATT_PREFETCH(ks, vts, j);
      for (;;) {
        __syncthreads();
        ATT_COMMIT();
        __syncthreads();
        const int jn = rem ? __builtin_ctz(rem) : -1;
        if (jn >= 0) { rem &= rem - 1u; ATT_PREFETCH(ks, vts, jn); } else { ATT_PREFETCH(kw, vtw, jlo); }
        const bool on = (selm >> j) & 1u;
        if (__ballot(on) != 0ull) {
          if (64 * j + 63 + 128 <= t0 + 8 * w) attn_tile<false, true>(Kt, Vt, brel_r, cfar, qf, qpos, j * 64, on, m_run, l_run, oacc, ql, hh);
          else attn_tile<false, false>(Kt, Vt, brel_r, cfar, qf, qpos, j * 64, on, m_run, l_run, oacc, ql, hh);
        }
        if (jn < 0) break;
        j = jn;
      }
      l_run += __shfl_xor(l_run, 32);
      const float sc = gt[8 + head] * (l_run > 0.f ? 1.f / l_run : 0.f);
#pragma unroll
      for (int dt = 0; dt < 2; ++dt)
#pragma unroll
        for (int i = 0; i < 16; ++i) of[dt][i] += sc * oacc[dt][i];
    }
    {
      float m_run = -1.0e30f, l_run = 0.f; f32x16 oacc[2]; zero16(oacc[0]); zero16(oacc[1]);
      for (int j = jlo; j <= jhi; ++j) {
        __syncthreads();
        ATT_COMMIT();
        __syncthreads();
        if (j < jhi) ATT_PREFETCH(kw, vtw, j + 1);
        if (64 * j + 63 + 128 <= t0 + 8 * w && 64 * j + 511 >= t0 + 8 * w + 7) attn_tile<true, true>(Kt, Vt, brel_r, cfar, qf, qpos, j * 64, true, m_run, l_run, oacc, ql, hh);
        else attn_tile<true, false>(Kt, Vt, brel_r, cfar, qf, qpos, j * 64, true, m_run, l_run, oacc, ql, hh);
      }
      l_run += __shfl_xor(l_run, 32);
      const float sc = gt[16 + head] * (l_run > 0.f ? 1.f / l_run : 0.f);
#pragma unroll
      for (int dt = 0; dt < 2; ++dt)
#pragma unroll
        for (int i = 0; i < 16; ++i) of[dt][i] += sc * oacc[dt][i];
    }
#undef ATT_PREFETCH
#undef ATT_COMMIT
  }
  {
    const u16* za = (const u16*)(p.ws + W_ZA) + tok * 512 + head * 64; u16* oa = (u16*)(p.ws + W_OA) + tok * 512 + head * 64;
#pragma unroll
    for (int dt = 0; dt < 2; ++dt)
#pragma unroll
      for (int q4 = 0; q4 < 4; ++q4) {
        const int dd = 32 * dt + 8 * q4 + 4 * hh;
        const uint2 z = *(const uint2*)(za + dd);
        uint2 o; o.x = pk2(of[dt][4 * q4] * bflo(z.x), of[dt][4 * q4 + 1] * bfhi(z.x)); o.y = pk2(of[dt][4 * q4 + 2] * bflo(z.y), of[dt][4 * q4 + 3] * bfhi(z.y));
        *(uint2*)(oa + dd) = o;
      }
  }
}
constexpr int P3_FIN = BATCH * 4 * 32;
constexpr int P3_ATT = BATCH * 2 * 32;
constexpr int P3_TOTAL = P3_FIN + P3_ATT;

constexpr int P4_TOTAL = G1_MT * 16;
DI void merge_a_tile(const Params& p, int it, char* lds) {
  const int tm = it >> 4, tn = it & 15;
  f32x16 aa[2][1], ab[2][1]; zero_acc<1>(aa); zero_acc<1>(ab);
  gemm_glds<1>(aa, (const u16*)(p.ws + W_OA) + (size_t)tm * 128 * 512, 512, (const u16*)(p.ws + W_WBAT) + (size_t)tn * 64 * 512, 512, 8, lds);
  gemm_glds<1>(ab, (const u16*)(p.ws + W_OB) + (size_t)tm * 128 * 512, 512, (const u16*)(p.ws + W_WBBT) + (size_t)tn * 64 * 512, 512, 8, lds);
  const int tid = otid(), lane = tid & 63, wave = tid >> 6, wm = wave >> 1, wn = wave & 1, r = lane & 31, h = lane >> 5;
#pragma unroll
  for (int mi = 0; mi < 2; ++mi) {
    const int c = tn * 64 + wn * 32 + r;
#pragma unroll
    for (int i = 0; i < 16; ++i) {
      const size_t off = (size_t)(tm * 128 + wm * 64 + mi * 32 + crow(i, h)) * 1024 + c;
      const float y = bf2f(((const u16*)(p.ws + W_SA))[off]) * aa[mi][0][i] + bf2f(((const u16*)(p.ws + W_SB))[off]) * ab[mi][0][i];
      ((u16*)(p.ws + W_Y))[off] = f2bf(y);
    }
  }
}
constexpr int P5_TOTAL = G1_MT * 8;
DI void merge_b_tile(const Params& p, int it, char* lds) {
  const int tm = it >> 3, tn = it & 7;
  f32x16 acc[2][2]; zero_acc<2>(acc);
  gemm_glds<2>(acc, (const u16*)(p.ws + W_Y) + (size_t)tm * 128 * 1024, 1024, (const u16*)(p.ws + W_WOUTT) + (size_t)tn * 128 * 1024, 1024, 16, lds);
  const int tid = otid(), lane = tid & 63, wave = tid >> 6, wm = wave >> 1, wn = wave & 1, r = lane & 31, h = lane >> 5;
  const float* xin = (tm < 128) ? p.x_prompt : (p.x_sample - (size_t)NTP * 1024);
#pragma unroll
  for (int mi = 0; mi < 2; ++mi) {
#pragma unroll
    for (int i = 0; i < 16; ++i) {
      const size_t row = (size_t)(tm * 128 + wm * 64 + mi * 32 + crow(i, h));
      float ss = 0.f;
#pragma unroll
      for (int ni = 0; ni < 2; ++ni) {
        const int c = tn * 128 + wn * 64 + ni * 32 + r;
        const float hv = acc[mi][ni][i] + xin[row * 1024 + c];
        p.out[row * 1024 + c] = hv; ss += hv * hv;
      }
      ss += __shfl_xor(ss, 1); ss += __shfl_xor(ss, 2); ss += __shfl_xor(ss, 4); ss += __shfl_xor(ss, 8); ss += __shfl_xor(ss, 16);
      if (r == 0) ((float*)(p.ws + W_SS))[row * 16 + tn * 2 + wn] = ss;
    }
  }
}
constexpr int P6_TOTAL = NT / 4;
DI void final_norm_item(const Params& p, int it) {
  const int tid_ = otid(), lane = tid_ & 63, wave = tid_ >> 6; const size_t row = (size_t)it * 4 + wave;
  const float* ssp = (const float*)(p.ws + W_SS) + row * 16;
  float ss = 0.f;
#pragma unroll
  for (int i = 0; i < 16; ++i) ss += ssp[i];
  const float rs = rsqrtf(ss * (1.f / 1024.f) + 1e-6f);
  float* o = p.out + row * 1024;
#pragma unroll
  for (int i = 0; i < 4; ++i) {
    float4 v = *(float4*)(o + (i * 64 + lane) * 4); const float4 gg = *(const float4*)(p.final_g + (i * 64 + lane) * 4);
    v.x *= rs * gg.x; v.y *= rs * gg.y; v.z *= rs * gg.z; v.w *= rs * gg.w;
    *(float4*)(o + (i * 64 + lane) * 4) = v;
  }
}


#define XB_TMO      128
#define XB_XCNT(j)  (256  + 64 * (j))
#define XB_XSUB(j)  (1280 + 64 * (j))
#define XB_XGEN(j)  (2304 + 64 * (j))
#define XB_TOP      3328
#define XB_TOPGEN   3392
#define XCD_BAR_WORDS 3456
#define XB_SPIN_CAP (1u << 18)
#define LAS __attribute__((address_space(3)))
DI unsigned xb_ld(unsigned* p)              { return __hip_atomic_load(p, __ATOMIC_RELAXED, __HIP_MEMORY_SCOPE_AGENT); }
DI unsigned xb_add(unsigned* p, unsigned v) { return __hip_atomic_fetch_add(p, v, __ATOMIC_RELAXED, __HIP_MEMORY_SCOPE_AGENT); }
DI unsigned xb_xcc_id() { return (unsigned)__builtin_amdgcn_s_getreg((3 << 11) | 20) & 0xFu; }
#define XB_SPIN(cond, bar) do { unsigned _sp = 0; while (cond) { __builtin_amdgcn_s_sleep(1); \
    if ((++_sp & 255u) == 0u) { if (xb_ld(&(bar)[XB_TMO])) break; if (_sp > XB_SPIN_CAP) { atomicAdd(&(bar)[XB_TMO], 1u); break; } } } } while (0)
struct XcdBarrier { unsigned* bar; unsigned x; unsigned nloc, nx; };
DI XcdBarrier xcd_barrier_post(unsigned* bar) {
  XcdBarrier b; b.bar = bar; b.x = xb_xcc_id(); b.nloc = 0u; b.nx = 0u;
  if (threadIdx.x == 0) (void)xb_add(&bar[XB_XCNT(b.x)], 1u);
  return b;
}
DI void xcd_barrier_complete(unsigned* bar, unsigned x, unsigned& nloc, unsigned& nx) {
  const unsigned G = gridDim.x * gridDim.y * gridDim.z;
  unsigned sum, cnt, mine, sp = 0u;
  for (;;) {
    sum = 0u; cnt = 0u; mine = 0u;
#pragma unroll
    for (unsigned j = 0; j < 16; ++j) { const unsigned c = xb_ld(&bar[XB_XCNT(j)]); sum += c; cnt += (c > 0u) ? 1u : 0u; mine = (j == x) ? c : mine; }
    if (sum == G) break;
    __builtin_amdgcn_s_sleep(1);
    if ((++sp & 255u) == 0u) { if (xb_ld(&bar[XB_TMO])) break; if (sp > XB_SPIN_CAP) { atomicAdd(&bar[XB_TMO], 1u); break; } }
  }
  nloc = mine > 0u ? mine : 1u; nx = cnt > 0u ? cnt : 1u;
}
DI void xcd_barrier(XcdBarrier& b) {
  asm volatile("s_waitcnt vmcnt(0)" ::: "memory");
  __syncthreads();
  if (threadIdx.x == 0) {
    unsigned* bar = b.bar;
    __builtin_amdgcn_s_waitcnt(0);
    unsigned nloc = b.nloc, nx = b.nx;
    if (nloc == 0u) { xcd_barrier_complete(bar, b.x, nloc, nx); b.nloc = nloc; b.nx = nx; }
    const unsigned old = xb_add(&bar[XB_XSUB(b.x)], 1u);
    const unsigned gen = old / nloc;
    if (old + 1u == (gen + 1u) * nloc) {
      __builtin_amdgcn_fence(__ATOMIC_RELEASE, "agent");
      asm volatile("s_waitcnt vmcnt(0)" ::: "memory");
      const unsigned og = xb_add(&bar[XB_TOP], 1u);
      const unsigned tg = og / nx;
      if (og + 1u == (tg + 1u) * nx) xb_add(&bar[XB_TOPGEN], 1u);
      else XB_SPIN(xb_ld(&bar[XB_TOPGEN]) == tg, bar);
      __builtin_amdgcn_fence(__ATOMIC_ACQUIRE, "agent");
      xb_add(&bar[XB_XGEN(b.x)], 1u);
      asm volatile("s_waitcnt vmcnt(0)" ::: "memory");
    } else {
      XB_SPIN(xb_ld(&bar[XB_XGEN(b.x)]) == gen, bar);
      __builtin_amdgcn_fence(__ATOMIC_ACQUIRE, "agent");
      asm volatile("s_waitcnt vmcnt(0)" ::: "memory");
    }
  }
  __syncthreads();
}


template <int PH>
DI void run_phase(const Params& p, char* lds_all) {
  const int half = __builtin_amdgcn_readfirstlane(threadIdx.x >> 8);
  const int vb = blockIdx.x * 2 + half, nvb = gridDim.x * 2;
  char* lds = lds_all + half * 65536;
  if (PH == 0) { for (int it = vb; it < P0_TOTAL; it += nvb) phase0_item(p, it, lds); }
  if (PH == 1) {
    for (int it = vb; it < P1_CMP; it += nvb) phase1_item(p, it, lds);
    const int x = blockIdx.x & 7, nli = (gridDim.x >> 3) * 2;
    constexpr int NSN = (G1_NT + 7) / 8, NS = ((G1_MT + 7) / 8) * NSN;
    for (int S = x; S < NS; S += 8)
      for (int li = (blockIdx.x >> 3) * 2 + half; li < 64; li += nli) {
        const int tm = (S / NSN) * 8 + (li & 7), tn = (S % NSN) * 8 + (li >> 3);
        const bool ok = tm < G1_MT && tn < G1_NT;
        proj_tile(p, ok ? tm : 0, ok ? tn : 0, lds, ok);
      }
  }
  if (PH == 2) { for (int it = vb; it < P2_TOTAL; it += nvb) phase2_item(p, it, lds); }
  if (PH == 7) { for (int it = vb; it < H2_ITEMS; it += nvb) hgrn_h2_item(p, it); }
  if (PH == 3) {
    for (int it = vb; it < P3_FIN; it += nvb) hgrn_h3_item(p, it);
    for (int it = blockIdx.x; it < P3_ATT; it += gridDim.x) prompt_attn_item(p, it, lds_all);
  }
  if (PH == 4) { for (int it = vb; it < P4_TOTAL; it += nvb) merge_a_tile(p, it, lds); }
  if (PH == 5) { for (int it = vb; it < P5_TOTAL; it += nvb) merge_b_tile(p, it, lds); }
  if (PH == 6) { for (int it = vb; it < P6_TOTAL; it += nvb) final_norm_item(p, it); }
}

constexpr int LDS_DYN = 128 * 1024;
__global__ void __launch_bounds__(512, 2) k_mega(Params p) {
  extern __shared__ __attribute__((aligned(16))) char lds[];
  XcdBarrier bar = xcd_barrier_post((unsigned*)(p.ws + W_BAR));
  run_phase<0>(p, lds); xcd_barrier(bar);
  run_phase<1>(p, lds); xcd_barrier(bar);
  run_phase<2>(p, lds); xcd_barrier(bar);
  run_phase<7>(p, lds); xcd_barrier(bar);
  run_phase<3>(p, lds); xcd_barrier(bar);
  run_phase<4>(p, lds); xcd_barrier(bar);
  run_phase<5>(p, lds); xcd_barrier(bar);
  run_phase<6>(p, lds);
}

extern "C" void kernel_launch(void* const* d_in, const int* in_sizes, int n_in, void* d_out, int out_size,
                              void* d_ws, size_t ws_size, hipStream_t stream) {
  Params p{};
  p.x_prompt = (const float*)d_in[0]; p.x_sample = (const float*)d_in[1];
  p.cck = (const float*)d_in[2]; p.ccv = (const float*)d_in[3]; p.csk = (const float*)d_in[4]; p.csv = (const float*)d_in[5];
  p.swk = (const float*)d_in[6]; p.swv = (const float*)d_in[7]; p.shg = (const float*)d_in[8]; p.pt = (const int*)d_in[9];
  p.norm_g = (const float*)d_in[10]; p.w_in = (const float*)d_in[11];
  p.pos_k = (const float*)d_in[12]; p.w1_k = (const float*)d_in[13]; p.w2_k = (const float*)d_in[14];
  p.pos_v = (const float*)d_in[15]; p.w1_v = (const float*)d_in[16]; p.w2_v = (const float*)d_in[17];
  p.rel_bias = (const float*)d_in[18]; p.hg_lower = (const float*)d_in[19]; p.hg_norm_g = (const float*)d_in[20];
  p.w_ba = (const float*)d_in[21]; p.w_bb = (const float*)d_in[22]; p.w_out = (const float*)d_in[23]; p.final_g = (const float*)d_in[24];
  p.out = (float*)d_out; p.ws = (char*)d_ws;
  if ((size_t)out_size != O_END || ws_size < W_END) { fprintf(stderr, "kernel_launch: unexpected sizes out=%d ws=%zu (need %zu / %zu)\n", out_size, ws_size, (size_t)O_END, (size_t)W_END); return; }
  static int grid_blocks = 0;
  if (!grid_blocks) {
    int dev = 0, cus = 0, per_cu = 0;
    hipGetDevice(&dev);
    hipDeviceGetAttribute(&cus, hipDeviceAttributeMultiprocessorCount, dev);
    hipFuncSetAttribute((const void*)k_mega, hipFuncAttributeMaxDynamicSharedMemorySize, LDS_DYN);
    hipOccupancyMaxActiveBlocksPerMultiprocessor(&per_cu, k_mega, 512, LDS_DYN);
    if (per_cu < 1) fprintf(stderr, "kernel_launch: occupancy query reports %d blocks per CU\n", per_cu);
    grid_blocks = cus;
  }
  hipMemsetAsync((char*)d_ws + W_BAR, 0, XCD_BAR_WORDS * 4, stream);
  void* args[] = {&p};
  hipError_t e = hipLaunchCooperativeKernel((void*)k_mega, dim3(grid_blocks), dim3(512), args, LDS_DYN, stream);
  if (e != hipSuccess) fprintf(stderr, "cooperative launch failed: %s (grid %d)\n", hipGetErrorString(e), grid_blocks);
}
```

Measured before the change: 1.390 ms.

## Split sample attention per token, widen merge tiles, recompute final norm sums

```diff
diff --git a/kernel.hip b/kernel.hip
--- a/kernel.hip
+++ b/kernel.hip
@@ -59,7 +59,7 @@
 constexpr size_t W_OB = al256(W_OA + (size_t)NT * 512 * 2);
 constexpr size_t W_Y = al256(W_OB + (size_t)NT * 512 * 2);
 constexpr size_t W_SS = al256(W_Y + (size_t)NT * 1024 * 2);
-constexpr size_t W_ORAW = al256(W_SS + (size_t)NT * 16 * 4);
+constexpr size_t W_ORAW = al256(W_SS + (size_t)NT * 32 * 4);
 constexpr size_t W_OSS = al256(W_ORAW + (size_t)NTP * 512 * 4);
 constexpr size_t W_QG = al256(W_OSS + (size_t)NTP * 8 * 4);
 constexpr size_t W_DST = al256(W_QG + (size_t)NTP * 512 * 2);
@@ -121,9 +121,8 @@
 #pragma unroll
     for (int i = 0; i < 16; ++i) {
       const int kk = kb + 4 * i;
-      float v = 0.f;
-      if (n0 + n < N && k0 + kk < K) v = src[(size_t)(k0 + kk) * ldsrc + n0 + n];
-      tl[kk * 65 + n] = v;
+      const int nc = (n0 + n < N) ? n0 + n : N - 1, kc = (k0 + kk < K) ? k0 + kk : K - 1;
+      tl[kk * 65 + n] = src[(size_t)kc * ldsrc + nc];
     }
   }
   __syncthreads();
@@ -147,7 +146,7 @@
 constexpr int P0_TR = P0_WIN + P0_WBA + P0_WBB + P0_WOUT + P0_W1;
 constexpr int P0_C1 = 2;
 constexpr int P0_NORM = NT / 4;
-constexpr int P0_WCP = 2 * DEC_BATCH;
+constexpr int P0_WCP = 2 * DEC_BATCH * 8;
 constexpr int P0_PAD = NPAD - IN_COLS;
 constexpr int P0_TOTAL = P0_TR + P0_C1 + P0_NORM + P0_WCP + P0_PAD;
 
@@ -207,10 +206,13 @@
   }
   it -= P0_NORM;
   if (it < P0_WCP) {
-    const int kv = it / DEC_BATCH, b = it % DEC_BATCH;
-    const float4* src = (const float4*)((kv ? p.swv : p.swk) + ((size_t)b * 512 + 4) * 128);
-    float4* dst = (float4*)(p.out + O_SWK + (size_t)kv * DEC_BATCH * 512 * 128 + (size_t)b * 512 * 128);
-    for (int i = tid; i < 508 * 32; i += 256) dst[i] = src[i];
+    const int sl = it & 7, b = (it >> 3) % DEC_BATCH, kv = it / (8 * DEC_BATCH);
+    const float4* src = (const float4*)((kv ? p.swv : p.swk) + ((size_t)b * 512 + 4) * 128) + sl * 64 * 32;
+    float4* dst = (float4*)(p.out + O_SWK + (size_t)kv * DEC_BATCH * 512 * 128 + (size_t)b * 512 * 128) + sl * 64 * 32;
+    const int n = (sl == 7 ? 60 : 64) * 32;
+    const float4* __restrict__ sp = src; float4* __restrict__ dp = dst;
+#pragma unroll
+    for (int i = 0; i < 8; ++i) { const int idx = (tid + 256 * i < n) ? tid + 256 * i : n - 1; dp[idx] = sp[idx]; }
     return;
   }
   it -= P0_WCP;
@@ -436,6 +438,7 @@
   }
   __syncthreads();
   if (wn == 0) {
+    const float c1v[2] = {c1[r], c1[32 + r]};
 #pragma unroll
     for (int mi = 0; mi < 2; ++mi)
 #pragma unroll
@@ -443,9 +446,8 @@
 #pragma unroll
         for (int i = 0; i < 16; ++i) {
           const int n = wm * 64 + mi * 32 + crow(i, h), j = ni * 32 + r;
-          float hv = 0.f;
-          if (n < 127) hv = siluf_(acc[mi][ni][i] + T[(n + 1) * 65 + j] + c1[j]);
-          acc[mi][ni][i] = hv;
+          const float hv = siluf_(acc[mi][ni][i] + T[((n < 127) ? n + 1 : 127) * 65 + j] + c1v[ni]);
+          acc[mi][ni][i] = (n < 127) ? hv : 0.f;
         }
   }
   __syncthreads();
@@ -511,7 +513,7 @@
   float* S1 = p.out + O_SHG + (size_t)(b * 4 + h) * 128 * 128;
   const float v0 = sv[e], v1 = sv[128 + e], v2 = sv[256 + e], v3 = sv[384 + e];
   float o0 = 0.f, o1 = 0.f, o2 = 0.f, o3 = 0.f;
-#pragma unroll 4
+#pragma unroll 16
   for (int d = dh * 64; d < dh * 64 + 64; ++d) {
     float st = S0[(size_t)d * 128 + e];
     st = sf[d] * st + sk[d] * v0;             o0 += sq[d] * st;
@@ -738,176 +740,158 @@
   for (int k = sub; k < nk; k += 16) P[k * NR + row] *= inv;
 }
 
+DI void sa_load_bf16(const u16* rowp, bool ok, float4 (&kk)[16]) {
+#pragma unroll
+  for (int i = 0; i < 8; ++i) {
+    const uint4 u = ok ? ((const uint4*)rowp)[i] : make_uint4(0u, 0u, 0u, 0u);
+    kk[2 * i] = make_float4(bflo(u.x), bfhi(u.x), bflo(u.y), bfhi(u.y)); kk[2 * i + 1] = make_float4(bflo(u.z), bfhi(u.z), bflo(u.w), bfhi(u.w));
+  }
+}
+template <class VRow>
+DI void sa_pv(const float* P, int k0, int k1, const VRow& vrow, int lane, float (&o)[4]) {
+#pragma unroll 1
+  for (int kb = k0; kb < k1; kb += 32) {
+    float vv[32];
+#pragma unroll
+    for (int i = 0; i < 32; ++i) vv[i] = vrow((kb + i < k1) ? kb + i : k1 - 1, lane);
+#pragma unroll
+    for (int i = 0; i < 32; ++i) {
+      const int key = (kb + i < k1) ? kb + i : k1 - 1;
+      const float4 p4 = *(const float4*)(P + key * 4); const float v = (kb + i < k1) ? vv[i] : 0.f;
+      o[0] += p4.x * v; o[1] += p4.y * v; o[2] += p4.z * v; o[3] += p4.w * v;
+    }
+  }
+}
+template <int CTRL> DI float dppf(float v) { return __builtin_bit_cast(float, __builtin_amdgcn_update_dpp(0, __builtin_bit_cast(int, v), CTRL, 0xF, 0xF, false)); }
+DI float red16(float v) { v += dppf<0xB1>(v); v += dppf<0x4E>(v); v += dppf<0x141>(v); v += dppf<0x140>(v); return v; }
+template <class KRow, class Fin>
+DI void sa_tile4(const float4 (&q4)[4], float* Pdst, const KRow& krow, const Fin& fin, int lane) {
+  const int chunk = lane & 15, k4 = lane >> 4;
+  float4 kv[16];
+#pragma unroll
+  for (int i = 0; i < 16; ++i) kv[i] = krow(4 * i + k4, chunk);
+#pragma unroll
+  for (int i = 0; i < 16; ++i) {
+    float sr[4];
+#pragma unroll
+    for (int r = 0; r < 4; ++r) sr[r] = red16(q4[r].x * kv[i].x + q4[r].y * kv[i].y + q4[r].z * kv[i].z + q4[r].w * kv[i].w);
+    const float mine = (chunk == 0) ? sr[0] : ((chunk == 1) ? sr[1] : ((chunk == 2) ? sr[2] : sr[3]));
+    const float fv = fin(4 * i + k4, chunk & 3, mine);
+    if (chunk < 4) Pdst[(4 * i + k4) * 4 + chunk] = fv;
+  }
+}
 DI void sample_attn_item(const Params& p, int it, char* lds) {
-  const int b = it >> 1, g = it & 1, tid = otid(), lane = tid & 63, w = __builtin_amdgcn_readfirstlane(tid >> 6);
+  const int t = it & 3, g = (it >> 2) & 1, b = it >> 3, tid = otid(), lane = tid & 63, w = __builtin_amdgcn_readfirstlane(tid >> 6);
   float* qs = (float*)lds;
-  float* Sc = qs + 1024;
-  float* obuf = Sc + 9216;
-  float* ofin = obuf + 4096;
-  float* imp = ofin + 1024;
-  int* sel = (int*)(imp + 4 * 33);
-  float* btab = (float*)(sel + 32);
-  int* pts = (int*)(btab + 4 * 129);
-  __syncthreads();
+  float* Pc = qs + 256;
+  float* Pw = Pc + 512;
+  float* Ps = Pw + 2304;
+  float* obuf = Ps + 2048;
+  float* imp = obuf + 3072;
+  int* sel = (int*)(imp + 36);
+  int* pts = sel + 8;
+  float* btab = (float*)(pts + 16);
+  const size_t tok = (size_t)(NTP + b * 4 + t);
+  const int qpos = PAST + t, seq = BATCH + b;
+  __syncthreads();
+  qs[tid] = bf2f(((const u16*)(p.ws + W_Q))[tok * 512 + (g * 4 + (tid >> 6)) * 64 + lane]);
+  for (int i = tid; i < 4 * 129; i += 256) { const int r = i / 129, rel = i % 129; const int bk = rel < 128 ? T5B[rel] : 31; btab[i] = p.rel_bias[bk * 8 + g * 4 + r] * LOG2E; }
   if (tid < 16) pts[tid] = p.pt[b * 16 + tid];
-  for (int i = tid; i < 1024; i += 256) { const int row = i >> 6, dd = i & 63, t = row >> 2, r = row & 3;
-    qs[i] = bf2f(((const u16*)(p.ws + W_Q))[(size_t)(NTP + b * 4 + t) * 512 + (g * 4 + r) * 64 + dd]); }
-  for (int i = tid; i < 4 * 129; i += 256) { const int r = i / 129, rel = i % 129; const int bk = rel < 128 ? T5B[rel] : 31; btab[i] = p.rel_bias[bk * 8 + g * 4 + r] * LOG2E; }
-  __syncthreads();
-  const int seq = BATCH + b;
-  const float* gate = (const float*)(p.ws + W_GATE) + (size_t)(NTP + b * 4) * 24;
-  const int srow = tid >> 4, ssub = tid & 15;
-  if (w < 2) {
-    const int n = 64 * w + lane; const bool okn = n < 127;
-    float4 kk[16];
-    const uint4* kp = (const uint4*)((const u16*)(p.ws + W_KCMP) + ((size_t)(seq * 2 + g) * 128 + n) * 64);
-#pragma unroll
-    for (int i = 0; i < 8; ++i) { const uint4 u = kp[i]; kk[2 * i] = make_float4(bflo(u.x), bfhi(u.x), bflo(u.y), bfhi(u.y)); kk[2 * i + 1] = make_float4(bflo(u.z), bfhi(u.z), bflo(u.w), bfhi(u.w)); }
-    float sc[16]; sa_scores<16>(qs, kk, sc);
-#pragma unroll
-    for (int r = 0; r < 16; ++r) { const int rel = PAST + (r >> 2) - (16 * n + 31); sc[r] = okn ? sc[r] + btab[(r & 3) * 129 + (rel < 128 ? rel : 128)] : -3.0e38f; }
-#pragma unroll
-    for (int r4 = 0; r4 < 4; ++r4) *(float4*)(Sc + n * 16 + 4 * r4) = make_float4(sc[4 * r4], sc[4 * r4 + 1], sc[4 * r4 + 2], sc[4 * r4 + 3]);
-  }
-  __syncthreads();
-  sa_softmax<16>(Sc, 128, srow, ssub);
-  __syncthreads();
+  __syncthreads();
+  const float* fresh_wk = p.out + O_SWK + ((size_t)b * 512 + 508) * 128 + g * 64;
+  const float* fresh_wv = p.out + O_SWK + (size_t)DEC_BATCH * 512 * 128 + ((size_t)b * 512 + 508) * 128 + g * 64;
+  const float* fresh_sk = p.out + O_SCK + 2 * (size_t)NTS * 128 + (size_t)(b * 4) * 128 + g * 64;
+  const float* fresh_sv = p.out + O_SCK + 3 * (size_t)NTS * 128 + (size_t)(b * 4) * 128 + g * 64;
+  float4 q4[4];
+#pragma unroll
+  for (int r = 0; r < 4; ++r) q4[r] = *(const float4*)(qs + r * 64 + (lane & 15) * 4);
+  for (int ti = w; ti < 11; ti += 4) {
+    if (ti < 2) {
+      const u16* kc = (const u16*)(p.ws + W_KCMP) + (size_t)(seq * 2 + g) * 128 * 64;
+      sa_tile4(q4, Pc + ti * 256,
+               [&](int k, int c) { const int n = 64 * ti + k; const uint2 u = *(const uint2*)(kc + (size_t)n * 64 + c * 4); return make_float4(bflo(u.x), bfhi(u.x), bflo(u.y), bfhi(u.y)); },
+               [&](int k, int r, float sv) { const int n = 64 * ti + k; const int rel = qpos - (16 * n + 31); return (n < 127) ? sv + btab[r * 129 + (rel < 128 ? rel : 128)] : -3.0e38f; }, lane);
+    } else {
+      const int k0 = (ti - 2) * 64;
+      sa_tile4(q4, Pw + k0 * 4,
+               [&](int k, int c) { const int key = (k0 + k < 516) ? k0 + k : 515;
+                 const float* rp = (key < 512) ? (p.swk + ((size_t)b * 512 + key) * 128 + g * 64) : (fresh_wk + (size_t)(key - 512) * 128);
+                 return *(const float4*)(rp + c * 4); },
+               [&](int k, int r, float sv) { const int key = k0 + k; const int rel = qpos - (PAST - 512 + key);
+                 const bool ok = key < 516 && rel >= 0 && rel < 512; return ok ? sv + btab[r * 129 + (rel < 128 ? rel : 128)] : -3.0e38f; }, lane);
+    }
+  }
+  __syncthreads();
+  if (w == 0) {
+    sa_softmax<4>(Pc, 128, lane >> 4, lane & 15);
+    if (lane < 33) {
+      const int j = lane; float sm = 0.f;
+      for (int u = -1; u <= 3; ++u) { const int n = 4 * j + u; if (n >= 0 && n < 127) { const float4 p4 = *(const float4*)(Pc + n * 4); sm += (p4.x + p4.y + p4.z + p4.w) * ((u == -1 || u == 3) ? 1.f : 2.f); } }
+      imp[j] = sm;
+    }
+    if (lane == 0) {
+      sel[0] = 0; sel[1] = 31; sel[2] = 32;
+      unsigned taken = 0u;
+      for (int c = 0; c < 5; ++c) {
+        float best = -1.f; int bi = 1;
+        for (int j = 1; j <= 30; ++j) { const float v = imp[j]; if (!((taken >> j) & 1u) && v > best) { best = v; bi = j; } }
+        taken |= 1u << bi; sel[3 + c] = bi;
+      }
+    }
+  } else if (w == 1) {
+    sa_softmax<4>(Pw, 576, lane >> 4, lane & 15);
+  }
+  __syncthreads();
+  for (int jj = w; jj < 8; jj += 4) {
+    const int blk = sel[jj];
+    const float* kbase = (blk < 32) ? (p.csk + (((size_t)pts[blk >> 1] * 128 + (blk & 1) * 64) * 2 + g) * 64) : fresh_sk;
+    sa_tile4(q4, Ps + jj * 256,
+             [&](int k, int c) { const int kk = (blk < 32) ? k : (k & 3); return *(const float4*)(kbase + (size_t)kk * 128 + c * 4); },
+             [&](int k, int r, float sv) { const int rel = qpos - (blk * 64 + k); const bool ok = (blk < 32 || k < 4) && rel >= 0;
+               return ok ? sv + btab[r * 129 + (rel < 0 ? 0 : (rel < 128 ? rel : 128))] : -3.0e38f; }, lane);
+  }
   {
-    float o[16];
-#pragma unroll
-    for (int r = 0; r < 16; ++r) o[r] = 0.f;
-    const u16* vc = (const u16*)(p.ws + W_VCMP) + (size_t)(seq * 2 + g) * 128 * 64 + lane;
-    float vv[32];
-#pragma unroll
-    for (int i = 0; i < 32; ++i) { const int n = 32 * w + i; vv[i] = (n < 127) ? bf2f(vc[(size_t)n * 64]) : 0.f; }
-#pragma unroll
-    for (int i = 0; i < 32; ++i) {
-      const int n = 32 * w + i; const float v = vv[i];
-#pragma unroll
-      for (int r4 = 0; r4 < 4; ++r4) { const float4 p4 = *(const float4*)(Sc + n * 16 + 4 * r4); o[4 * r4] += p4.x * v; o[4 * r4 + 1] += p4.y * v; o[4 * r4 + 2] += p4.z * v; o[4 * r4 + 3] += p4.w * v; }
-    }
-#pragma unroll
-    for (int r = 0; r < 16; ++r) obuf[(w * 16 + r) * 64 + lane] = o[r];
-  }
-  if (tid < 4 * 33) {
-    const int t = tid / 33, j = tid % 33; float sm = 0.f;
-    for (int u = -1; u <= 3; ++u) { const int n = 4 * j + u; if (n >= 0 && n < 127) { const float4 p4 = *(const float4*)(Sc + n * 16 + 4 * t); sm += (p4.x + p4.y + p4.z + p4.w) * ((u == -1 || u == 3) ? 1.f : 2.f); } }
-    imp[tid] = sm;
-  }
-  __syncthreads();
-  for (int i = tid; i < 1024; i += 256) { const int row = i >> 6; ofin[i] = gate[(row >> 2) * 24 + g * 4 + (row & 3)] * (obuf[i] + obuf[1024 + i] + obuf[2048 + i] + obuf[3072 + i]); }
-  if (tid < 4) {
-    const int t = tid; int* sl = sel + t * 8; sl[0] = 0; sl[1] = 31; sl[2] = 32;
-    unsigned taken = 0u;
-    for (int c = 0; c < 5; ++c) {
-      float best = -1.f; int bi = 1;
-      for (int j = 1; j <= 30; ++j) { const float v = imp[t * 33 + j]; if (!((taken >> j) & 1u) && v > best) { best = v; bi = j; } }
-      taken |= 1u << bi; sl[3 + c] = bi;
-    }
-  }
+    float oc[4] = {0.f, 0.f, 0.f, 0.f}, ow[4] = {0.f, 0.f, 0.f, 0.f};
+    const u16* vc = (const u16*)(p.ws + W_VCMP) + (size_t)(seq * 2 + g) * 128 * 64;
+    sa_pv(Pc, 32 * w, (32 * w + 32 < 127) ? 32 * w + 32 : 127, [&](int k, int l) { return bf2f(vc[(size_t)k * 64 + l]); }, lane, oc);
+    const float* vst = p.swv + (size_t)b * 512 * 128 + g * 64;
+    sa_pv(Pw, 129 * w, 129 * w + 129, [&](int k, int l) { const float* rp = (k < 512) ? (vst + (size_t)k * 128) : (fresh_wv + (size_t)(k - 512) * 128); return rp[l]; }, lane, ow);
+#pragma unroll
+    for (int r = 0; r < 4; ++r) { obuf[((0 * 4 + w) * 4 + r) * 64 + lane] = oc[r]; obuf[((1 * 4 + w) * 4 + r) * 64 + lane] = ow[r]; }
+  }
+  __syncthreads();
+  if (w == 0) sa_softmax<4>(Ps, 512, lane >> 4, lane & 15);
   __syncthreads();
   {
-    float* P = Sc + w * 2048;
-    const int t = w; const int* sl = sel + t * 8;
-    const float* fresh_k = p.out + O_SCK + 2 * (size_t)NTS * 128 + (size_t)(b * 4) * 128 + g * 64;
-    const float* fresh_v = p.out + O_SCK + 3 * (size_t)NTS * 128 + (size_t)(b * 4) * 128 + g * 64;
-    float4 kk[16], kn[16];
-    { const int blk = sl[0]; const float* kbase; bool okk;
-      if (blk < 32) { kbase = p.csk + (((size_t)pts[blk >> 1] * 128 + (blk & 1) * 64) * 2 + g) * 64; okk = true; } else { kbase = fresh_k; okk = lane < 4; }
-      sa_load_f32(kbase + (size_t)(okk ? lane : 0) * 128, okk, kk); }
-    for (int jj = 0; jj < 8; ++jj) {
-      const int blk = sl[jj];
-      if (jj < 7) {
-        const int bn = sl[jj + 1]; const float* kbase; bool okn;
-        if (bn < 32) { kbase = p.csk + (((size_t)pts[bn >> 1] * 128 + (bn & 1) * 64) * 2 + g) * 64; okn = true; } else { kbase = fresh_k; okn = lane < 4; }
-        sa_load_f32(kbase + (size_t)(okn ? lane : 0) * 128, okn, kn);
-      }
-      const bool okk = (blk < 32) || (lane < 4);
-      float sc[4]; sa_scores<4>(qs + 4 * t * 64, kk, sc);
-      const int rel = PAST + t - (blk * 64 + lane);
-      const bool ok = okk && rel >= 0;
-      const int bi = rel < 0 ? 0 : (rel < 128 ? rel : 128);
-      *(float4*)(P + (jj * 64 + lane) * 4) = make_float4(ok ? sc[0] + btab[bi] : -3.0e38f, ok ? sc[1] + btab[129 + bi] : -3.0e38f,
-                                                        ok ? sc[2] + btab[258 + bi] : -3.0e38f, ok ? sc[3] + btab[387 + bi] : -3.0e38f);
-#pragma unroll
-      for (int i = 0; i < 16; ++i) kk[i] = kn[i];
-    }
-    __syncthreads();
-    sa_softmax<4>(P, 512, lane >> 4, lane & 15);
-    __syncthreads();
-    float o[4] = {0.f, 0.f, 0.f, 0.f};
-    for (int jj = 0; jj < 8; ++jj) {
-      const int blk = sl[jj];
+    float os[4] = {0.f, 0.f, 0.f, 0.f};
+    for (int jj = 2 * w; jj < 2 * w + 2; ++jj) {
+      const int blk = sel[jj];
       const float* vbase; int ns;
-      if (blk < 32) { vbase = p.csv + (((size_t)pts[blk >> 1] * 128 + (blk & 1) * 64) * 2 + g) * 64; ns = 64; }
-      else { vbase = fresh_v; ns = 4; }
-#pragma unroll 1
-      for (int s0 = 0; s0 < ns; s0 += 32) {
-        float vv[32];
-#pragma unroll
-        for (int i = 0; i < 32; ++i) vv[i] = (s0 + i < ns) ? vbase[(size_t)(s0 + i) * 128 + lane] : 0.f;
-#pragma unroll
-        for (int i = 0; i < 32; ++i) {
-          const float4 p4 = *(const float4*)(P + (jj * 64 + s0 + i) * 4);
-          o[0] += p4.x * vv[i]; o[1] += p4.y * vv[i]; o[2] += p4.z * vv[i]; o[3] += p4.w * vv[i];
-        }
-      }
-    }
-#pragma unroll
-    for (int r = 0; r < 4; ++r) ofin[(4 * t + r) * 64 + lane] += gate[t * 24 + 8 + g * 4 + r] * o[r];
+      if (blk < 32) { vbase = p.csv + (((size_t)pts[blk >> 1] * 128 + (blk & 1) * 64) * 2 + g) * 64; ns = 64; } else { vbase = fresh_sv; ns = 4; }
+      sa_pv(Ps + jj * 64 * 4, 0, ns, [&](int k, int l) { return vbase[(size_t)k * 128 + l]; }, lane, os);
+    }
+#pragma unroll
+    for (int r = 0; r < 4; ++r) obuf[((2 * 4 + w) * 4 + r) * 64 + lane] = os[r];
   }
   __syncthreads();
   {
-    const float* fresh_k = p.out + O_SWK + ((size_t)b * 512 + 508) * 128 + g * 64;
-    const float* fresh_v = p.out + O_SWK + (size_t)DEC_BATCH * 512 * 128 + ((size_t)b * 512 + 508) * 128 + g * 64;
-    for (int j = w; j < 9; j += 4) {
-      const int key = j * 64 + lane; const bool okk = key < 516;
-      const float* rowp = (key < 512) ? (p.swk + ((size_t)b * 512 + key) * 128 + g * 64) : (fresh_k + (size_t)(okk ? key - 512 : 0) * 128);
-      float4 kk[16]; sa_load_f32(rowp, okk, kk);
-      float sc[16]; sa_scores<16>(qs, kk, sc);
-#pragma unroll
-      for (int r = 0; r < 16; ++r) {
-        const int rel = PAST + (r >> 2) - (PAST - 512 + key);
-        const bool ok = okk && rel >= 0 && rel < 512;
-        sc[r] = ok ? sc[r] + btab[(r & 3) * 129 + (rel < 128 ? rel : 128)] : -3.0e38f;
-      }
-#pragma unroll
-      for (int r4 = 0; r4 < 4; ++r4) *(float4*)(Sc + key * 16 + 4 * r4) = make_float4(sc[4 * r4], sc[4 * r4 + 1], sc[4 * r4 + 2], sc[4 * r4 + 3]);
-    }
-    __syncthreads();
-    sa_softmax<16>(Sc, 576, srow, ssub);
-    __syncthreads();
-    float o[16];
-#pragma unroll
-    for (int r = 0; r < 16; ++r) o[r] = 0.f;
-    const float* vst = p.swv + (size_t)b * 512 * 128 + g * 64 + lane;
-#pragma unroll 1
-    for (int k0 = 129 * w; k0 < 129 * w + 129; k0 += 32) {
-      float vv[32];
-#pragma unroll
-      for (int i = 0; i < 32; ++i) { const int key = k0 + i; vv[i] = (key >= 129 * w + 129 || key >= 516) ? 0.f : ((key < 512) ? vst[(size_t)key * 128] : fresh_v[(size_t)(key - 512) * 128 + lane]); }
-#pragma unroll
-      for (int i = 0; i < 32; ++i) {
-        const int key = (k0 + i < 576) ? k0 + i : 575; const float v = (k0 + i < 129 * w + 129) ? vv[i] : 0.f;
-#pragma unroll
-        for (int r4 = 0; r4 < 4; ++r4) { const float4 p4 = *(const float4*)(Sc + key * 16 + 4 * r4); o[4 * r4] += p4.x * v; o[4 * r4 + 1] += p4.y * v; o[4 * r4 + 2] += p4.z * v; o[4 * r4 + 3] += p4.w * v; }
-      }
-    }
-#pragma unroll
-    for (int r = 0; r < 16; ++r) obuf[(w * 16 + r) * 64 + lane] = o[r];
-  }
-  __syncthreads();
-  for (int i = tid; i < 1024; i += 256) {
-    const int row = i >> 6, dd = i & 63, t = row >> 2, r = row & 3, hd = g * 4 + r; const size_t tok = (size_t)(NTP + b * 4 + t);
-    const float o = ofin[i] + gate[t * 24 + 16 + hd] * (obuf[i] + obuf[1024 + i] + obuf[2048 + i] + obuf[3072 + i]);
-    ((u16*)(p.ws + W_OA))[tok * 512 + hd * 64 + dd] = f2bf(o * bf2f(((const u16*)(p.ws + W_ZA))[tok * 512 + hd * 64 + dd]));
-  }
-  __syncthreads();
+    const int r = tid >> 6, hd = g * 4 + r;
+    const float* gt = (const float*)(p.ws + W_GATE) + tok * 24;
+    float o = 0.f;
+#pragma unroll
+    for (int br = 0; br < 3; ++br) {
+      float a = 0.f;
+#pragma unroll
+      for (int ww = 0; ww < 4; ++ww) a += obuf[((br * 4 + ww) * 4 + r) * 64 + lane];
+      o += gt[(br == 0 ? 0 : (br == 1 ? 16 : 8)) + hd] * a;
+    }
+    ((u16*)(p.ws + W_OA))[tok * 512 + hd * 64 + lane] = f2bf(o * bf2f(((const u16*)(p.ws + W_ZA))[tok * 512 + hd * 64 + lane]));
+  }
 }
 
 constexpr int P2_HP = BATCH * 4 * 32;
 constexpr int P2_CMP = BATCH * 2 * 2;
-constexpr int P2_SA = DEC_BATCH * 2;
+constexpr int P2_SA = DEC_BATCH * 2 * 4;
 constexpr int P2_HS = DEC_BATCH * 4;
 constexpr int P2_TOTAL = P2_HP + P2_CMP + P2_SA + P2_HS;
 DI void phase2_item(const Params& p, int it, char* lds) {
@@ -1214,29 +1198,35 @@
 constexpr int P3_ATT = BATCH * 2 * 32;
 constexpr int P3_TOTAL = P3_FIN + P3_ATT;
 
-constexpr int P4_TOTAL = G1_MT * 16;
+constexpr int P4_TOTAL = 128 * 8 + 4 * 16;
+template <int NI>
+DI void merge_a_tile_t(const Params& p, int tm, int tn, char* lds) {
+  f32x16 aa[2][NI], ab[2][NI]; zero_acc<NI>(aa); zero_acc<NI>(ab);
+  gemm_glds<NI>(aa, (const u16*)(p.ws + W_OA) + (size_t)tm * 128 * 512, 512, (const u16*)(p.ws + W_WBAT) + (size_t)tn * 64 * NI * 512, 512, 8, lds);
+  gemm_glds<NI>(ab, (const u16*)(p.ws + W_OB) + (size_t)tm * 128 * 512, 512, (const u16*)(p.ws + W_WBBT) + (size_t)tn * 64 * NI * 512, 512, 8, lds);
+  const int tid = otid(), lane = tid & 63, wave = tid >> 6, wm = wave >> 1, wn = wave & 1, r = lane & 31, h = lane >> 5;
+#pragma unroll
+  for (int mi = 0; mi < 2; ++mi)
+#pragma unroll
+    for (int ni = 0; ni < NI; ++ni) {
+      const int c = tn * 64 * NI + wn * 32 * NI + ni * 32 + r;
+#pragma unroll
+      for (int i = 0; i < 16; ++i) {
+        const size_t off = (size_t)(tm * 128 + wm * 64 + mi * 32 + crow(i, h)) * 1024 + c;
+        const float y = bf2f(((const u16*)(p.ws + W_SA))[off]) * aa[mi][ni][i] + bf2f(((const u16*)(p.ws + W_SB))[off]) * ab[mi][ni][i];
+        ((u16*)(p.ws + W_Y))[off] = f2bf(y);
+      }
+    }
+}
 DI void merge_a_tile(const Params& p, int it, char* lds) {
-  const int tm = it >> 4, tn = it & 15;
-  f32x16 aa[2][1], ab[2][1]; zero_acc<1>(aa); zero_acc<1>(ab);
-  gemm_glds<1>(aa, (const u16*)(p.ws + W_OA) + (size_t)tm * 128 * 512, 512, (const u16*)(p.ws + W_WBAT) + (size_t)tn * 64 * 512, 512, 8, lds);
-  gemm_glds<1>(ab, (const u16*)(p.ws + W_OB) + (size_t)tm * 128 * 512, 512, (const u16*)(p.ws + W_WBBT) + (size_t)tn * 64 * 512, 512, 8, lds);
-  const int tid = otid(), lane = tid & 63, wave = tid >> 6, wm = wave >> 1, wn = wave & 1, r = lane & 31, h = lane >> 5;
-#pragma unroll
-  for (int mi = 0; mi < 2; ++mi) {
-    const int c = tn * 64 + wn * 32 + r;
-#pragma unroll
-    for (int i = 0; i < 16; ++i) {
-      const size_t off = (size_t)(tm * 128 + wm * 64 + mi * 32 + crow(i, h)) * 1024 + c;
-      const float y = bf2f(((const u16*)(p.ws + W_SA))[off]) * aa[mi][0][i] + bf2f(((const u16*)(p.ws + W_SB))[off]) * ab[mi][0][i];
-      ((u16*)(p.ws + W_Y))[off] = f2bf(y);
-    }
-  }
-}
-constexpr int P5_TOTAL = G1_MT * 8;
-DI void merge_b_tile(const Params& p, int it, char* lds) {
-  const int tm = it >> 3, tn = it & 7;
-  f32x16 acc[2][2]; zero_acc<2>(acc);
-  gemm_glds<2>(acc, (const u16*)(p.ws + W_Y) + (size_t)tm * 128 * 1024, 1024, (const u16*)(p.ws + W_WOUTT) + (size_t)tn * 128 * 1024, 1024, 16, lds);
+  if (it < 1024) merge_a_tile_t<2>(p, it >> 3, it & 7, lds);
+  else { it -= 1024; merge_a_tile_t<1>(p, 128 + (it >> 4), it & 15, lds); }
+}
+constexpr int P5_TOTAL = 128 * 8 + 4 * 16;
+template <int NI>
+DI void merge_b_tile_t(const Params& p, int tm, int tn, char* lds) {
+  f32x16 acc[2][NI]; zero_acc<NI>(acc);
+  gemm_glds<NI>(acc, (const u16*)(p.ws + W_Y) + (size_t)tm * 128 * 1024, 1024, (const u16*)(p.ws + W_WOUTT) + (size_t)tn * 64 * NI * 1024, 1024, 16, lds);
   const int tid = otid(), lane = tid & 63, wave = tid >> 6, wm = wave >> 1, wn = wave & 1, r = lane & 31, h = lane >> 5;
   const float* xin = (tm < 128) ? p.x_prompt : (p.x_sample - (size_t)NTP * 1024);
 #pragma unroll
@@ -1244,35 +1234,33 @@
 #pragma unroll
     for (int i = 0; i < 16; ++i) {
       const size_t row = (size_t)(tm * 128 + wm * 64 + mi * 32 + crow(i, h));
-      float ss = 0.f;
-#pragma unroll
-      for (int ni = 0; ni < 2; ++ni) {
-        const int c = tn * 128 + wn * 64 + ni * 32 + r;
-        const float hv = acc[mi][ni][i] + xin[row * 1024 + c];
-        p.out[row * 1024 + c] = hv; ss += hv * hv;
-      }
-      ss += __shfl_xor(ss, 1); ss += __shfl_xor(ss, 2); ss += __shfl_xor(ss, 4); ss += __shfl_xor(ss, 8); ss += __shfl_xor(ss, 16);
-      if (r == 0) ((float*)(p.ws + W_SS))[row * 16 + tn * 2 + wn] = ss;
-    }
-  }
+#pragma unroll
+      for (int ni = 0; ni < NI; ++ni) {
+        const int c = tn * 64 * NI + wn * 32 * NI + ni * 32 + r;
+        p.out[row * 1024 + c] = acc[mi][ni][i] + xin[row * 1024 + c];
+      }
+    }
+  }
+}
+DI void merge_b_tile(const Params& p, int it, char* lds) {
+  if (it < 1024) merge_b_tile_t<2>(p, it >> 3, it & 7, lds);
+  else { it -= 1024; merge_b_tile_t<1>(p, 128 + (it >> 4), it & 15, lds); }
 }
 constexpr int P6_TOTAL = NT / 4;
 DI void final_norm_item(const Params& p, int it) {
   const int tid_ = otid(), lane = tid_ & 63, wave = tid_ >> 6; const size_t row = (size_t)it * 4 + wave;
-  const float* ssp = (const float*)(p.ws + W_SS) + row * 16;
-  float ss = 0.f;
-#pragma unroll
-  for (int i = 0; i < 16; ++i) ss += ssp[i];
+  float* o = p.out + row * 1024;
+  float4 v[4]; float ss = 0.f;
+#pragma unroll
+  for (int i = 0; i < 4; ++i) { v[i] = *(const float4*)(o + (i * 64 + lane) * 4); ss += v[i].x * v[i].x + v[i].y * v[i].y + v[i].z * v[i].z + v[i].w * v[i].w; }
+  ss = wave_sum(ss);
   const float rs = rsqrtf(ss * (1.f / 1024.f) + 1e-6f);
-  float* o = p.out + row * 1024;
 #pragma unroll
   for (int i = 0; i < 4; ++i) {
-    float4 v = *(float4*)(o + (i * 64 + lane) * 4); const float4 gg = *(const float4*)(p.final_g + (i * 64 + lane) * 4);
-    v.x *= rs * gg.x; v.y *= rs * gg.y; v.z *= rs * gg.z; v.w *= rs * gg.w;
-    *(float4*)(o + (i * 64 + lane) * 4) = v;
-  }
-}
-
+    const float4 gg = *(const float4*)(p.final_g + (i * 64 + lane) * 4);
+    *(float4*)(o + (i * 64 + lane) * 4) = make_float4(v[i].x * rs * gg.x, v[i].y * rs * gg.y, v[i].z * rs * gg.z, v[i].w * rs * gg.w);
+  }
+}
 
 #define XB_TMO      128
 #define XB_XCNT(j)  (256  + 64 * (j))
```

Measured after the change: 1.267 ms. 8.8% less time.
